# Kernel optimization log

Measured on AMD Instinct MI355X. Metric: run time of the kernel, lower is better.

Reference implementation:

```python
"""One inference step (DEPTH=2 layers) of an interleaved hybrid decoder trunk, run for a prompt group and a sample group that share all weights.

Layer i uses token mixer (i mod 2): even layers use a causal multi-scale pooling mixer (PoolFormer style), odd layers a short gated convolution mixer (LFM2 style).
Every layer is: x += mixer(rmsnorm(x)); x += memory cross-attention(rmsnorm(x), mem K/V); x += squared-ReLU MLP(rmsnorm(x)). One final RMSNorm.

Inputs:
  x_prompt     (BATCH, SEQ, D_MODEL)        new sequences, positions 0..SEQ-1
  x_sample     (DEC_BATCH, DEC_SEQ, D_MODEL) new tokens at positions PAST_LEN..PAST_LEN+DEC_SEQ-1
  state_pool   (N_POOL_LAYERS, DEC_BATCH, POOL_STATE, D_MODEL)  last 15 normalised input rows of each pooling layer
  state_conv   (N_CONV_LAYERS, DEC_BATCH, CONV_STATE, D_CONV)   last 2 gated conv-input rows of each conv layer
  cache_mem_k  (DEPTH, DEC_BATCH, N_MEM, MEM_HEADS, MEM_HEAD_DIM) per-layer memory keys of the sample group
  cache_mem_v  (DEPTH, DEC_BATCH, N_MEM, MEM_HEADS, MEM_HEAD_DIM) per-layer memory values of the sample group
  mem_prompt   (BATCH, N_MEM, D_MODEL)       memory tokens of the prompt group
  weights      stacked per layer / per mixer-layer

Returns the tuple
  (y_prompt        (BATCH, SEQ, D_MODEL),
   y_sample        (DEC_BATCH, DEC_SEQ, D_MODEL),
   new_pool_prompt (N_POOL_LAYERS, BATCH, POOL_STATE, D_MODEL),
   new_conv_prompt (N_CONV_LAYERS, BATCH, CONV_STATE, D_CONV),
   mem_k_prompt    (DEPTH, BATCH, N_MEM, MEM_HEADS, MEM_HEAD_DIM),
   mem_v_prompt    (DEPTH, BATCH, N_MEM, MEM_HEADS, MEM_HEAD_DIM),
   new_pool_sample (N_POOL_LAYERS, DEC_BATCH, POOL_STATE, D_MODEL),
   new_conv_sample (N_CONV_LAYERS, DEC_BATCH, CONV_STATE, D_CONV))
"""
import jax, jax.numpy as jnp
from jax import lax

D_MODEL = 1024
BATCH = 8
SEQ = 2048
DEPTH = 2
DEC_BATCH = 128
DEC_SEQ = 1
PAST_LEN = 16384

N_MIXERS = 2
N_POOL_LAYERS = (DEPTH + N_MIXERS - 1) // N_MIXERS
N_CONV_LAYERS = DEPTH // N_MIXERS
POOL_WINDOWS = (2, 4, 8, 16)
N_POOL_GROUPS = len(POOL_WINDOWS)
POOL_GROUP = D_MODEL // N_POOL_GROUPS
POOL_STATE = max(POOL_WINDOWS) - 1
CONV_WIDTH = 3
CONV_STATE = CONV_WIDTH - 1
D_CONV = D_MODEL
D_FF = 4 * D_MODEL
N_MEM = 256
MEM_HEADS = 4
MEM_HEAD_DIM = D_MODEL // MEM_HEADS
EPS = 1e-6


def rmsnorm(x, g):
    xf = x.astype(jnp.float32)
    y = xf * lax.rsqrt(jnp.mean(xf * xf, axis=-1, keepdims=True) + EPS)
    return (y * g.astype(jnp.float32)).astype(x.dtype)


def pool_mixer(u, prev, start_pos, w_pool, scale):
    """u: (B,T,D) normalised input; prev: (B,POOL_STATE,D) earlier rows (zeros before position 0).
    Group g: mean over trailing window POOL_WINDOWS[g] (count = available positions) minus the token,
    then per-group linear map and per-channel scale."""
    b, t, d = u.shape
    ext = jnp.concatenate([prev, u], axis=1)
    c = jnp.cumsum(ext.astype(jnp.float32), axis=1)
    c = jnp.pad(c, ((0, 0), (1, 0), (0, 0)))
    end = c[:, POOL_STATE + 1:POOL_STATE + 1 + t]
    pos = start_pos + jnp.arange(t)
    means = []
    for g, w in enumerate(POOL_WINDOWS):
        sl = slice(g * POOL_GROUP, (g + 1) * POOL_GROUP)
        begin = c[:, POOL_STATE + 1 - w:POOL_STATE + 1 - w + t, sl]
        cnt = jnp.minimum(pos + 1, w).astype(jnp.float32)[None, :, None]
        means.append((end[..., sl] - begin) / cnt)
    pooled = jnp.concatenate(means, axis=-1) - u.astype(jnp.float32)
    pooled = pooled.reshape(b, t, N_POOL_GROUPS, POOL_GROUP).astype(u.dtype)
    y = jnp.einsum('btgc,gce->btge', pooled, w_pool).reshape(b, t, d)
    return y * scale, ext[:, -POOL_STATE:]


def conv_mixer(u, prev, w_in, w_conv, w_out):
    """y = W_out(B * conv3(C * h)), [B, C, h] = u @ W_in. prev: (B,CONV_STATE,D_CONV) earlier conv inputs."""
    t = u.shape[1]
    bch = jnp.einsum('btd,de->bte', u, w_in)
    gate_b, gate_c, h = jnp.split(bch, 3, axis=-1)
    ext = jnp.concatenate([prev, gate_c * h], axis=1)
    conv = ext[:, 0:t] * w_conv[0]
    for k in range(1, CONV_WIDTH):
        conv = conv + ext[:, k:k + t] * w_conv[k]
    y = jnp.einsum('bte,ed->btd', gate_b * conv, w_out)
    return y, ext[:, -CONV_STATE:]


def mem_kv(mem, g_mem, w_kv):
    b, n, _ = mem.shape
    kv = jnp.einsum('bnd,de->bne', rmsnorm(mem, g_mem), w_kv)
    k, v = jnp.split(kv, 2, axis=-1)
    return (k.reshape(b, n, MEM_HEADS, MEM_HEAD_DIM), v.reshape(b, n, MEM_HEADS, MEM_HEAD_DIM))


def mem_attend(u, k, v, w_q, w_o):
    b, t, d = u.shape
    q = jnp.einsum('btd,de->bte', u, w_q).reshape(b, t, MEM_HEADS, MEM_HEAD_DIM)
    s = jnp.einsum('bthd,bnhd->bhtn', q, k).astype(jnp.float32) * (MEM_HEAD_DIM ** -0.5)
    p = jax.nn.softmax(s, axis=-1).astype(v.dtype)
    o = jnp.einsum('bhtn,bnhd->bthd', p, v).reshape(b, t, d)
    return jnp.einsum('btd,de->bte', o, w_o)


def sq_relu_mlp(u, w_up, w_down):
    h = jax.nn.relu(jnp.einsum('btd,df->btf', u, w_up))
    return jnp.einsum('btf,fd->btd', h * h, w_down)


def trunk(x, pool_prev, conv_prev, mem_k, mem_v, start_pos,
          g_mix, g_attn, g_ffn, g_final, w_pool, pool_scale,
          w_conv_in, w_conv, w_conv_out, w_q, w_o, w_up, w_down):
    new_pool, new_conv = [], []
    for i in range(DEPTH):
        j = i // N_MIXERS
        u = rmsnorm(x, g_mix[i])
        if i % N_MIXERS == 0:
            y, st = pool_mixer(u, pool_prev[j], start_pos, w_pool[j], pool_scale[j])
            new_pool.append(st)
        else:
            y, st = conv_mixer(u, conv_prev[j], w_conv_in[j], w_conv[j], w_conv_out[j])
            new_conv.append(st)
        x = x + y
        x = x + mem_attend(rmsnorm(x, g_attn[i]), mem_k[i], mem_v[i], w_q[i], w_o[i])
        x = x + sq_relu_mlp(rmsnorm(x, g_ffn[i]), w_up[i], w_down[i])
    return rmsnorm(x, g_final), jnp.stack(new_pool), jnp.stack(new_conv)


def setup_inputs(seed: int = 0) -> dict:
    key = jax.random.key(seed)
    ks = jax.random.split(key, 24)
    f32 = jnp.float32
    nrm = lambda k, shape, s: jax.random.normal(k, shape, f32) * s
    gain = lambda k, shape: 1.0 + 0.05 * jax.random.normal(k, shape, f32)
    mem_shape = (DEPTH, DEC_BATCH, N_MEM, MEM_HEADS, MEM_HEAD_DIM)
    return {
        "x_prompt": nrm(ks[0], (BATCH, SEQ, D_MODEL), 1.0),
        "x_sample": nrm(ks[1], (DEC_BATCH, DEC_SEQ, D_MODEL), 1.0),
        "state_pool": nrm(ks[2], (N_POOL_LAYERS, DEC_BATCH, POOL_STATE, D_MODEL), 1.0),
        "state_conv": nrm(ks[3], (N_CONV_LAYERS, DEC_BATCH, CONV_STATE, D_CONV), 1.0),
        "cache_mem_k": nrm(ks[4], mem_shape, 1.0),
        "cache_mem_v": nrm(ks[5], mem_shape, 1.0),
        "mem_prompt": nrm(ks[6], (BATCH, N_MEM, D_MODEL), 1.0),
        "g_mix": gain(ks[7], (DEPTH, D_MODEL)),
        "g_attn": gain(ks[8], (DEPTH, D_MODEL)),
        "g_mem": gain(ks[9], (DEPTH, D_MODEL)),
        "g_ffn": gain(ks[10], (DEPTH, D_MODEL)),
        "g_final": gain(ks[11], (D_MODEL,)),
        "w_pool": nrm(ks[12], (N_POOL_LAYERS, N_POOL_GROUPS, POOL_GROUP, POOL_GROUP), POOL_GROUP ** -0.5),
        "pool_scale": 0.5 + 0.1 * jax.random.normal(ks[13], (N_POOL_LAYERS, D_MODEL), f32),
        "w_conv_in": nrm(ks[14], (N_CONV_LAYERS, D_MODEL, 3 * D_CONV), D_MODEL ** -0.5),
        "w_conv": nrm(ks[15], (N_CONV_LAYERS, CONV_WIDTH, D_CONV), CONV_WIDTH ** -0.5),
        "w_conv_out": nrm(ks[16], (N_CONV_LAYERS, D_CONV, D_MODEL), D_CONV ** -0.5),
        "w_q": nrm(ks[17], (DEPTH, D_MODEL, D_MODEL), D_MODEL ** -0.5),
        "w_kv": nrm(ks[18], (DEPTH, D_MODEL, 2 * D_MODEL), D_MODEL ** -0.5),
        "w_o": nrm(ks[19], (DEPTH, D_MODEL, D_MODEL), D_MODEL ** -0.5),
        "w_up": nrm(ks[20], (DEPTH, D_MODEL, D_FF), D_MODEL ** -0.5),
        "w_down": nrm(ks[21], (DEPTH, D_FF, D_MODEL), D_FF ** -0.5),
    }


def reference(x_prompt, x_sample, state_pool, state_conv, cache_mem_k, cache_mem_v, mem_prompt,
              g_mix, g_attn, g_mem, g_ffn, g_final, w_pool, pool_scale,
              w_conv_in, w_conv, w_conv_out, w_q, w_kv, w_o, w_up, w_down):
    kvs = [mem_kv(mem_prompt, g_mem[i], w_kv[i]) for i in range(DEPTH)]
    mem_k_prompt = jnp.stack([kv[0] for kv in kvs])
    mem_v_prompt = jnp.stack([kv[1] for kv in kvs])
    b = x_prompt.shape[0]
    pool0 = jnp.zeros((N_POOL_LAYERS, b, POOL_STATE, D_MODEL), x_prompt.dtype)
    conv0 = jnp.zeros((N_CONV_LAYERS, b, CONV_STATE, D_CONV), x_prompt.dtype)
    y_prompt, new_pool_prompt, new_conv_prompt = trunk(
        x_prompt, pool0, conv0, mem_k_prompt, mem_v_prompt, 0,
        g_mix, g_attn, g_ffn, g_final, w_pool, pool_scale,
        w_conv_in, w_conv, w_conv_out, w_q, w_o, w_up, w_down)
    y_sample, new_pool_sample, new_conv_sample = trunk(
        x_sample, state_pool, state_conv, cache_mem_k, cache_mem_v, PAST_LEN,
        g_mix, g_attn, g_ffn, g_final, w_pool, pool_scale,
        w_conv_in, w_conv, w_conv_out, w_q, w_o, w_up, w_down)
    return (y_prompt, y_sample, new_pool_prompt, new_conv_prompt, mem_k_prompt, mem_v_prompt,
            new_pool_sample, new_conv_sample)
```

## Files before the change

### kernel.hip

```cpp
#include <hip/hip_runtime.h>
#include <cstdio>
#include <cstdint>

#define DBG_SCALE_MASK 0x00
#define DBGF(k) (((DBG_SCALE_MASK >> (k)) & 1) ? 0.8f : 1.0f)
#ifndef MK_PER_PHASE
#define MK_PER_PHASE 0
#endif

constexpr int D = 1024, BATCH = 8, SEQ = 2048, MP = BATCH * SEQ  , MS = 128  ;
constexpr int NMEM = 256, NH = 4, HD = 256, FF = 4096, MEMROWS = BATCH * NMEM  ;
constexpr float EPS = 1e-6f;
constexpr float QSCALE = 0.0625f * 1.4426950408889634f;

constexpr size_t OY = 0, OYS = 16777216, OPP = 16908288, OCP = 17031168, OMK = 17047552, OMV = 21241856, OPS = 25436160, OCS = 27402240;

#define SWZ_XOR(v, m) __builtin_bit_cast(float, __builtin_amdgcn_ds_swizzle(__builtin_bit_cast(int, (float)(v)), (((m) << 10) | 0x1f)))
__device__ __forceinline__ void swap32(float& a, float& b) { asm volatile("s_nop 1\n\tv_permlane32_swap_b32 %0, %1\n\ts_nop 1" : "+v"(a), "+v"(b)); }
__device__ __forceinline__ float add_x32(float v) { float a = v, b = v; swap32(a, b); return a + b; }
__device__ __forceinline__ float max_x32(float v) { float a = v, b = v; swap32(a, b); return fmaxf(a, b); }
__device__ __forceinline__ float add_x16_x32(float v) { v += SWZ_XOR(v, 16); return add_x32(v); }
__device__ __forceinline__ float max_x16_x32(float v) { v = fmaxf(v, SWZ_XOR(v, 16)); return max_x32(v); }
__device__ __forceinline__ float wave_sum(float v) { v += SWZ_XOR(v, 1); v += SWZ_XOR(v, 2); v += SWZ_XOR(v, 4); v += SWZ_XOR(v, 8); v += SWZ_XOR(v, 16); return add_x32(v); }
__device__ __forceinline__ float wave_max(float v) { v = fmaxf(v, SWZ_XOR(v, 1)); v = fmaxf(v, SWZ_XOR(v, 2)); v = fmaxf(v, SWZ_XOR(v, 4)); v = fmaxf(v, SWZ_XOR(v, 8)); v = fmaxf(v, SWZ_XOR(v, 16)); return max_x32(v); }

namespace pg8 {
#define PG8_LAS __attribute__((address_space(3)))
typedef unsigned short bf16_t;
typedef short bf16x8 __attribute__((ext_vector_type(8)));
typedef float f32x4 __attribute__((ext_vector_type(4)));
typedef float f32x2 __attribute__((ext_vector_type(2)));
typedef unsigned u32x4 __attribute__((ext_vector_type(4)));
typedef unsigned u32x2 __attribute__((ext_vector_type(2)));
constexpr int BM = 256, BK = 64, HALF = 128, HTB = HALF * BK * 2, STAGE_BYTES = 8 * HTB, NXCD = 8, WGM = 8;

__host__ __device__ __forceinline__ int lds_byte(int r, int c) { const int st = (r >> 4) * 2 + (c >> 5), rr = r & 15, cc = c & 31, ob = rr * 64 + cc * 2; return st * 1024 + (ob ^ (((ob >> 9) & 1) << 5)); }
__host__ __device__ __forceinline__ void stage_rc(int b, int& R, int& C) { const int st = b / 1024, sb = b % 1024, swz = sb ^ (((sb >> 9) & 1) << 5); R = (st >> 1) * 16 + swz / 64; C = (st & 1) * 32 + (swz % 64) / 2; }
__host__ __device__ __forceinline__ int perm32(int rho) { const int n = rho >> 4, i = rho & 15; return 8 * (i >> 2) + 4 * n + (i & 3); }

struct Unit { int pm, pn; };
struct Gemm { int lda, ldb, K; };

__device__ __forceinline__ unsigned cvt_pk_bf16(float lo, float hi) { unsigned r; asm volatile("v_cvt_pk_bf16_f32 %0, %1, %2" : "=v"(r) : "v"(lo), "v"(hi)); return r; }

struct StaticOrder {
    int nM, nN, nwg, G, c;
    const char* A; const char* B; size_t astep, bstep, apn;
    __device__ void init(int nM_, int nN_, int G_, int c_, const void* A_, size_t astep_, const void* B_, size_t bstep_, size_t apn_ = 0) {
        nM = nM_; nN = nN_; nwg = nM * nN; G = G_; c = c_; A = (const char*)A_; B = (const char*)B_; astep = astep_; bstep = bstep_; apn = apn_; }
    __device__ bool next(int i, Unit& u) const {
        const long L = (long)i * G + c; if (L >= nwg) return false;
        int wgid = (int)L; { const int q = nwg / NXCD, r = nwg % NXCD, xcd = wgid % NXCD, off = wgid / NXCD; wgid = (xcd < r ? xcd * (q + 1) : r * (q + 1) + (xcd - r) * q) + off; }
        const int nig = WGM * nN, gid = wgid / nig, fm = gid * WGM, gsz = (nM - fm) < WGM ? (nM - fm) : WGM;
        u.pm = fm + ((wgid % nig) % gsz); u.pn = (wgid % nig) / gsz; return true;
    }
    __device__ __forceinline__ const char* aptr(const Unit& u) const { return A + (size_t)u.pm * astep + (size_t)u.pn * apn; }
    __device__ __forceinline__ const char* bptr(const Unit& u) const { return B + (size_t)u.pn * bstep; }
};
struct KvOrder {
    int G, c; const char* A; const char* B;
    __device__ bool next(int i, Unit& u) const { const int L = i * G + c; if (L >= 128) return false; u.pm = L >> 3; u.pn = L & 7; return true; }
    __device__ __forceinline__ const char* aptr(const Unit& u) const { return A + (size_t)u.pm * (256 * 1024 * 2); }
    __device__ __forceinline__ const char* bptr(const Unit& u) const { return B + (size_t)((u.pm >> 3) * 2048 + u.pn * 256) * (1024 * 2); }
};
struct SingleOrder {
    Unit u0; const char* A; const char* B;
    __device__ bool next(int i, Unit& u) const { if (i) return false; u = u0; return true; }
    __device__ __forceinline__ const char* aptr(const Unit&) const { return A; }
    __device__ __forceinline__ const char* bptr(const Unit&) const { return B; }
};


struct EpiRes {
    static constexpr bool PERM = false, AFTER_DRAIN = false;
    const float* base; float* out; bf16_t* xg; const float* gnext; float* ssq; const float* cscale;
    __device__ __forceinline__ void operator()(const f32x4 (&acc)[2][2][4][2], const Unit& u, int wr, int wc, int fr, int fq) const {
        const int col0 = u.pn * BM + wc * 32 + 4 * fq;
        f32x4 gv[2][2], cs[2][2];
#pragma unroll
        for (int bj = 0; bj < 2; ++bj)
#pragma unroll
            for (int n = 0; n < 2; ++n) { gv[bj][n] = *(const f32x4*)(gnext + col0 + bj * HALF + n * 16);
                cs[bj][n] = cscale ? *(const f32x4*)(cscale + col0 + bj * HALF + n * 16) : (f32x4){1.f, 1.f, 1.f, 1.f}; }
#pragma unroll
        for (int ai = 0; ai < 2; ++ai)
#pragma unroll
            for (int m = 0; m < 4; ++m) { const int row = u.pm * BM + ai * HALF + wr * 64 + m * 16 + fr; const size_t off = (size_t)row * D + col0; float ss = 0.f;
#pragma unroll
                for (int bj = 0; bj < 2; ++bj)
#pragma unroll
                    for (int n = 0; n < 2; ++n) { const f32x4 b = *(const f32x4*)(base + off + bj * HALF + n * 16); const f32x4 v = b + acc[ai][bj][m][n] * cs[bj][n];
                        *(f32x4*)(out + off + bj * HALF + n * 16) = v; ss += (v[0] * v[0] + v[1] * v[1]) + (v[2] * v[2] + v[3] * v[3]);
                        const f32x4 w = v * gv[bj][n]; u32x2 p; p.x = cvt_pk_bf16(w[0], w[1]); p.y = cvt_pk_bf16(w[2], w[3]); *(u32x2*)(xg + off + bj * HALF + n * 16) = p; }
                ss = add_x16_x32(ss);
                if (fq == 0) ssq[(size_t)row * 16 + u.pn * 4 + wc] = ss; }
    }
};
__device__ __forceinline__ float rstd_from_ssq16(const float* ssq, int row) {
    const f32x4* sp = (const f32x4*)(ssq + (size_t)row * 16); const f32x4 s = (sp[0] + sp[1]) + (sp[2] + sp[3]);
    return __builtin_amdgcn_rsqf(((s[0] + s[1]) + (s[2] + s[3])) * (1.0f / D) + EPS);
}
template <int MODE> struct EpiRow {
    static constexpr bool PERM = true, AFTER_DRAIN = false;
    bf16_t* O; int ldc; const float* ssq; float scale; bf16_t* O2; float* convout;
    __device__ __forceinline__ void operator()(const f32x4 (&acc)[2][2][4][2], const Unit& u, int wr, int wc, int fr, int fq) const {
        const int colw = wc * 32 + 8 * fq;
#pragma unroll
        for (int ai = 0; ai < 2; ++ai)
#pragma unroll
            for (int m = 0; m < 4; ++m) { const int row = u.pm * BM + ai * HALF + wr * 64 + m * 16 + fr; const float rs = rstd_from_ssq16(ssq, row);
                if (MODE == 2 && u.pn >= 4) {
                    const float r2 = rs * rs; const f32x4 v0 = acc[ai][0][m][0] * acc[ai][1][m][0] * r2, v1 = acc[ai][0][m][1] * acc[ai][1][m][1] * r2;
                    const int ch = (u.pn - 4) * 128 + colw;
                    u32x4 w; w.x = cvt_pk_bf16(v0[0], v0[1]); w.y = cvt_pk_bf16(v0[2], v0[3]); w.z = cvt_pk_bf16(v1[0], v1[1]); w.w = cvt_pk_bf16(v1[2], v1[3]);
                    *(u32x4*)(O2 + (size_t)row * D + ch) = w;
                    const int t = row & (SEQ - 1);
                    if (t >= SEQ - 2) { float* cp = convout + ((size_t)(row >> 11) * 2 + (t - (SEQ - 2))) * D + ch; *(f32x4*)cp = v0; *(f32x4*)(cp + 4) = v1; }
                } else {
                    const float sc = (MODE == 0) ? rs * scale : rs;
#pragma unroll
                    for (int bj = 0; bj < 2; ++bj) { f32x4 v0 = acc[ai][bj][m][0] * sc, v1 = acc[ai][bj][m][1] * sc;
                        if (MODE == 1) {
#pragma unroll
                            for (int j = 0; j < 4; ++j) { const float a = fmaxf(v0[j], 0.f), b = fmaxf(v1[j], 0.f); v0[j] = a * a; v1[j] = b * b; } }
                        u32x4 w; w.x = cvt_pk_bf16(v0[0], v0[1]); w.y = cvt_pk_bf16(v0[2], v0[3]); w.z = cvt_pk_bf16(v1[0], v1[1]); w.w = cvt_pk_bf16(v1[2], v1[3]);
                        *(u32x4*)(O + (size_t)row * ldc + u.pn * BM + bj * HALF + colw) = w; }
                } }
    }
};
struct EpiBf16 {
    static constexpr bool PERM = true, AFTER_DRAIN = false;
    bf16_t* O; int ldc;
    __device__ __forceinline__ void operator()(const f32x4 (&acc)[2][2][4][2], const Unit& u, int wr, int wc, int fr, int fq) const {
        const int colw = u.pn * BM + wc * 32 + 8 * fq;
#pragma unroll
        for (int ai = 0; ai < 2; ++ai)
#pragma unroll
            for (int m = 0; m < 4; ++m) { const int row = u.pm * BM + ai * HALF + wr * 64 + m * 16 + fr;
#pragma unroll
                for (int bj = 0; bj < 2; ++bj) { const f32x4 v0 = acc[ai][bj][m][0], v1 = acc[ai][bj][m][1];
                    u32x4 w; w.x = cvt_pk_bf16(v0[0], v0[1]); w.y = cvt_pk_bf16(v0[2], v0[3]); w.z = cvt_pk_bf16(v1[0], v1[1]); w.w = cvt_pk_bf16(v1[2], v1[3]);
                    *(u32x4*)(O + (size_t)row * ldc + colw + bj * HALF) = w; } }
    }
};
struct EpiKV {
    static constexpr bool PERM = false, AFTER_DRAIN = false;
    float* outk; float* outv; bf16_t* Kb; bf16_t* Vt;
    __device__ __forceinline__ void operator()(const f32x4 (&acc)[2][2][4][2], const Unit& u, int wr, int wc, int fr, int fq) const {
        const int layer = u.pm >> 3; const bool isV = u.pn >= 4; const int col0 = (u.pn & 3) * BM + wc * 32 + 4 * fq;
        float* outp = isV ? outv : outk;
#pragma unroll
        for (int ai = 0; ai < 2; ++ai)
#pragma unroll
            for (int m = 0; m < 4; ++m) { const int rowl = (u.pm & 7) * BM + ai * HALF + wr * 64 + m * 16 + fr; const size_t off = ((size_t)layer * MEMROWS + rowl) * D + col0;
#pragma unroll
                for (int bj = 0; bj < 2; ++bj)
#pragma unroll
                    for (int n = 0; n < 2; ++n) { const f32x4 v = acc[ai][bj][m][n]; *(f32x4*)(outp + off + bj * HALF + n * 16) = v;
                        if (!isV) { u32x2 p; p.x = cvt_pk_bf16(v[0], v[1]); p.y = cvt_pk_bf16(v[2], v[3]); *(u32x2*)(Kb + off + bj * HALF + n * 16) = p; }
                        else { const int b = rowl >> 8, nn = rowl & 255; bf16_t* vp = Vt + ((size_t)(layer * BATCH + b) * D + col0 + bj * HALF + n * 16) * NMEM + nn;
                            const unsigned p0 = cvt_pk_bf16(v[0], v[1]), p1 = cvt_pk_bf16(v[2], v[3]);
                            vp[0] = (bf16_t)(p0 & 0xffffu); vp[NMEM] = (bf16_t)(p0 >> 16); vp[2 * NMEM] = (bf16_t)(p1 & 0xffffu); vp[3 * NMEM] = (bf16_t)(p1 >> 16); } } }
    }
};
struct EpiSoftmax {
    static constexpr bool PERM = true, AFTER_DRAIN = true;
    bf16_t* P;
    __device__ __forceinline__ void operator()(const f32x4 (&)[2][2][4][2], const Unit&, int, int, int, int) const {}
    __device__ __forceinline__ void fused(f32x4 (&acc)[2][2][4][2], const Unit& u, int wr, int wc, int fr, int fq, PG8_LAS unsigned char* lds, int wid, int lane) const {
        PG8_LAS float* Pm = (PG8_LAS float*)lds;
        PG8_LAS float* Ps = (PG8_LAS float*)(lds + 4096);
#pragma unroll
        for (int ai = 0; ai < 2; ++ai)
#pragma unroll
            for (int m = 0; m < 4; ++m) { float mx = -3.0e38f;
#pragma unroll
                for (int bj = 0; bj < 2; ++bj)
#pragma unroll
                    for (int n = 0; n < 2; ++n) { const f32x4 x = acc[ai][bj][m][n]; mx = fmaxf(mx, fmaxf(fmaxf(x[0], x[1]), fmaxf(x[2], x[3]))); }
                mx = max_x16_x32(mx);
                if (fq == 0) Pm[(ai * HALF + wr * 64 + m * 16 + fr) * 4 + wc] = mx; }
        asm volatile("s_waitcnt lgkmcnt(0)" ::: "memory"); __builtin_amdgcn_s_barrier(); asm volatile("" ::: "memory");
#pragma unroll
        for (int ai = 0; ai < 2; ++ai)
#pragma unroll
            for (int m = 0; m < 4; ++m) { const int r = ai * HALF + wr * 64 + m * 16 + fr; const f32x4 q = *(const PG8_LAS f32x4*)(Pm + r * 4);
                const float mx = fmaxf(fmaxf(q[0], q[1]), fmaxf(q[2], q[3])); float s = 0.f;
#pragma unroll
                for (int bj = 0; bj < 2; ++bj)
#pragma unroll
                    for (int n = 0; n < 2; ++n) { f32x4 x = acc[ai][bj][m][n];
#pragma unroll
                        for (int j = 0; j < 4; ++j) { x[j] = __builtin_amdgcn_exp2f(x[j] - mx); s += x[j]; }
                        acc[ai][bj][m][n] = x; }
                s = add_x16_x32(s);
                if (fq == 0) Ps[r * 4 + wc] = s; }
        asm volatile("s_waitcnt lgkmcnt(0)" ::: "memory"); __builtin_amdgcn_s_barrier(); asm volatile("" ::: "memory");
        const int colw = wc * 32 + 8 * fq;
#pragma unroll
        for (int ai = 0; ai < 2; ++ai)
#pragma unroll
            for (int m = 0; m < 4; ++m) { const int r = ai * HALF + wr * 64 + m * 16 + fr; const f32x4 q = *(const PG8_LAS f32x4*)(Ps + r * 4);
                const float inv = __builtin_amdgcn_rcpf((q[0] + q[1]) + (q[2] + q[3]));
#pragma unroll
                for (int bj = 0; bj < 2; ++bj) { const f32x4 v0 = acc[ai][bj][m][0] * inv, v1 = acc[ai][bj][m][1] * inv;
                    u32x4 w; w.x = cvt_pk_bf16(v0[0], v0[1]); w.y = cvt_pk_bf16(v0[2], v0[3]); w.z = cvt_pk_bf16(v1[0], v1[1]); w.w = cvt_pk_bf16(v1[2], v1[3]);
                    *(u32x4*)(P + (size_t)r * 256 + bj * HALF + colw) = w; } }
    }
};

template <class Epi, class Sched, bool ALIGN_EPI>
__device__ __forceinline__ void gemm_phase(PG8_LAS unsigned char* lds, const Gemm g, const Sched& S, const Epi& E, int tid) {
    asm volatile("" : "+v"(tid));
    const int wid = __builtin_amdgcn_readfirstlane(tid >> 6), lane = tid & 63, wr = wid >> 2, wc = wid & 3, fr = lane & 15, fq = lane >> 4;
    const int nt = g.K / BK;
    unsigned voffA[2], voffB[2];
#pragma unroll
    for (int i = 0; i < 2; ++i) { int R, C; stage_rc(tid * 16 + i * 8192, R, C); const int Rb = Epi::PERM ? ((R & ~31) + perm32(R & 31)) : R;
        voffA[i] = (unsigned)(R * g.lda + C) * 2u; voffB[i] = (unsigned)(Rb * g.ldb + C) * 2u; }
    const size_t kstep = (size_t)(BK * 2);
    const size_t hstepA = (size_t)HALF * g.lda * 2, hstepB = (size_t)HALF * g.ldb * 2;
    const unsigned ldsw = (unsigned)wid * 1024u;
    const int aoff = lds_byte(wr * 64 + fr, fq * 8), boff = lds_byte(wc * 32 + fr, fq * 8);
#define PG8_SA(b, h) (((b) * 2 + (h)) * HTB)
#define PG8_SB(b, h) ((4 + (b) * 2 + (h)) * HTB)
#define PG8_STAGE(bufoff, gbase, voff) do { _Pragma("unroll") for (int _i = 0; _i < 2; ++_i) \
        __builtin_amdgcn_global_load_lds((const unsigned*)((const char*)(gbase) + (voff)[_i]), (PG8_LAS unsigned*)(lds + (bufoff) + ldsw + _i * 8192), 16, 0, 0); } while (0)
#define PG8_LDA(dst, b, h) do { _Pragma("unroll") for (int m = 0; m < 4; ++m) _Pragma("unroll") for (int k = 0; k < 2; ++k) dst[m][k] = *(const PG8_LAS bf16x8*)(lds + PG8_SA(b, h) + aoff + m * 2048 + k * 1024); } while (0)
#define PG8_LDB(dst, b, h) do { _Pragma("unroll") for (int n = 0; n < 2; ++n) _Pragma("unroll") for (int k = 0; k < 2; ++k) dst[n][k] = *(const PG8_LAS bf16x8*)(lds + PG8_SB(b, h) + boff + n * 2048 + k * 1024); } while (0)
#define PG8_MMA(ai, bj, At, Bt) do { __builtin_amdgcn_s_setprio(1); _Pragma("unroll") for (int m = 0; m < 4; ++m) _Pragma("unroll") for (int n = 0; n < 2; ++n) _Pragma("unroll") for (int k = 0; k < 2; ++k) \
        acc[ai][bj][m][n] = __builtin_amdgcn_mfma_f32_16x16x32_bf16(Bt[n][k], At[m][k], acc[ai][bj][m][n], 0, 0, 0); __builtin_amdgcn_s_setprio(0); } while (0)
#define PG8_WAIT_V(n) asm volatile("s_waitcnt vmcnt(" #n ")" ::: "memory")
#define PG8_WAIT_L(n) asm volatile("s_waitcnt lgkmcnt(" #n ")" ::: "memory")
#define PG8_BAR __builtin_amdgcn_s_barrier()
#define PG8_SCHED __builtin_amdgcn_sched_barrier(0)
    Unit cur, nxt; int ui = 0;
    if (!S.next(0, cur)) return;
    f32x4 acc[2][2][4][2];
#pragma unroll
    for (int a = 0; a < 2; ++a)
#pragma unroll
        for (int b = 0; b < 2; ++b)
#pragma unroll
            for (int m = 0; m < 4; ++m)
#pragma unroll
                for (int n = 0; n < 2; ++n) acc[a][b][m][n] = (f32x4){0.f, 0.f, 0.f, 0.f};
    bf16x8 At[4][2], B0[2][2], B1[2][2];
    const char* cA = S.aptr(cur); const char* cB = S.bptr(cur);
    PG8_STAGE(PG8_SB(0, 0), cB, voffB); PG8_STAGE(PG8_SB(0, 1), cB + hstepB, voffB); PG8_STAGE(PG8_SA(0, 0), cA, voffA); PG8_STAGE(PG8_SA(0, 1), cA + hstepA, voffA);
    if (wr == 1) PG8_BAR;
    PG8_WAIT_V(2); PG8_BAR;
    PG8_STAGE(PG8_SB(1, 0), cB + kstep, voffB); PG8_STAGE(PG8_SA(1, 0), cA + kstep, voffA); PG8_STAGE(PG8_SB(1, 1), cB + hstepB + kstep, voffB);
    PG8_WAIT_V(6); PG8_BAR;
    for (;;) {
        const bool has_next = S.next(ui + 1, nxt);
        const char* nA = has_next ? S.aptr(nxt) : cA; const char* nB = has_next ? S.bptr(nxt) : cB;
        for (int t = 0; t < nt; t += 2) {
            const bool last = (t == nt - 2);
            const char* a1 = cA + (size_t)(t + 1) * kstep;
            const char* a2 = last ? nA : cA + (size_t)(t + 2) * kstep; const char* b2 = last ? nB : cB + (size_t)(t + 2) * kstep;
            const char* a3 = a2 + kstep; const char* b3 = b2 + kstep;
            PG8_LDB(B0, 0, 0); PG8_LDB(B1, 0, 1); PG8_SCHED; PG8_LDA(At, 0, 0); PG8_STAGE(PG8_SA(1, 1), a1 + hstepA, voffA);
            PG8_WAIT_V(8); PG8_WAIT_L(0); PG8_BAR; PG8_MMA(0, 0, At, B0); PG8_MMA(0, 1, At, B1); PG8_BAR; PG8_SCHED;
            PG8_LDA(At, 0, 1); PG8_STAGE(PG8_SB(0, 0), b2, voffB); PG8_STAGE(PG8_SB(0, 1), b2 + hstepB, voffB); PG8_STAGE(PG8_SA(0, 0), a2, voffA);
            PG8_WAIT_V(8); PG8_WAIT_L(0); PG8_BAR; PG8_MMA(1, 0, At, B0); PG8_MMA(1, 1, At, B1); PG8_BAR; PG8_SCHED;
            PG8_LDB(B0, 1, 0); PG8_LDB(B1, 1, 1); PG8_SCHED; PG8_LDA(At, 1, 0); PG8_STAGE(PG8_SA(0, 1), a2 + hstepA, voffA);
            PG8_WAIT_V(8); PG8_WAIT_L(0); PG8_BAR; PG8_MMA(0, 0, At, B0); PG8_MMA(0, 1, At, B1); PG8_BAR; PG8_SCHED;
            PG8_LDA(At, 1, 1); PG8_STAGE(PG8_SB(1, 0), b3, voffB); PG8_STAGE(PG8_SB(1, 1), b3 + hstepB, voffB); PG8_STAGE(PG8_SA(1, 0), a3, voffA);
            PG8_WAIT_V(8); PG8_WAIT_L(0); PG8_BAR; PG8_MMA(1, 0, At, B0); PG8_MMA(1, 1, At, B1); PG8_BAR; PG8_SCHED;
        }
        if constexpr (ALIGN_EPI) { if (wr == 0) PG8_BAR; }
        if constexpr (!Epi::AFTER_DRAIN) { E(acc, cur, wr, wc, fr, fq); }
        if (!has_next) break;
#pragma unroll
        for (int a = 0; a < 2; ++a)
#pragma unroll
            for (int b = 0; b < 2; ++b)
#pragma unroll
                for (int m = 0; m < 4; ++m)
#pragma unroll
                    for (int n = 0; n < 2; ++n) acc[a][b][m][n] = (f32x4){0.f, 0.f, 0.f, 0.f};
        cur = nxt; cA = nA; cB = nB; ++ui;
        if constexpr (ALIGN_EPI) { if (wr == 1) PG8_BAR; }
    }
    PG8_WAIT_V(0);
    if constexpr (!ALIGN_EPI) { if (wr == 0) PG8_BAR; }
    PG8_BAR;
    if constexpr (Epi::AFTER_DRAIN) { E.fused(acc, cur, wr, wc, fr, fq, lds, wid, lane); }
#undef PG8_SA
#undef PG8_SB
#undef PG8_STAGE
#undef PG8_LDA
#undef PG8_LDB
#undef PG8_MMA
#undef PG8_WAIT_V
#undef PG8_WAIT_L
#undef PG8_BAR
#undef PG8_SCHED
}
}

constexpr int NWAVES = 8, NTHREADS = 512;
constexpr size_t MiB = 1u << 20;
constexpr size_t WS_CTL = 0, CTL_ZERO_BYTES = 64 * 1024;
constexpr size_t WS_WPOOL = 1 * MiB;
constexpr size_t WS_WQ = 2 * MiB;
constexpr size_t WS_WO = 6 * MiB;
constexpr size_t WS_WKV = 10 * MiB;
constexpr size_t WS_WUP = 18 * MiB;
constexpr size_t WS_WDN = 34 * MiB;
constexpr size_t WS_WIN = 50 * MiB;
constexpr size_t WS_WOUT = 56 * MiB;
constexpr size_t WS_MN = 58 * MiB;
constexpr size_t WS_KB = 66 * MiB;
constexpr size_t WS_VT = 74 * MiB;
constexpr size_t WS_SSQ = 82 * MiB;
constexpr size_t WS_SMALL = 84 * MiB;
constexpr size_t WS_X = 96 * MiB;
constexpr size_t WS_XG = 160 * MiB;
constexpr size_t WS_P0 = 192 * MiB;
constexpr size_t WS_O = 224 * MiB;
constexpr size_t WS_CH = 256 * MiB;
constexpr size_t WS_PS = 288 * MiB;
constexpr size_t WS_H = 320 * MiB;
constexpr size_t WS_END = 448 * MiB;
constexpr size_t SS_X = WS_SMALL;
constexpr size_t SS_XG = SS_X + 512 * 1024;
constexpr size_t SS_SSQ = SS_XG + 256 * 1024;
constexpr size_t SS_P0 = SS_SSQ + 32 * 1024;
constexpr size_t SS_O = SS_P0 + 256 * 1024;
constexpr size_t SS_CH = SS_O + 256 * 1024;
constexpr size_t SS_H = SS_CH + 512 * 1024;
static_assert(SS_H + 1024 * 1024 <= WS_X, "sample buffers");
constexpr int CW_BAR = 4096;

constexpr int RING_OFF = 0, RING_BYTES = 131072;
constexpr int LDSCTL_OFF = RING_BYTES, MISC_OFF = LDSCTL_OFF + 320;
constexpr int LDS_BYTES = 147456;

#define GAS __attribute__((address_space(1)))
#define LAS __attribute__((address_space(3)))
typedef unsigned short bf16;
typedef unsigned v4u __attribute__((ext_vector_type(4)));
typedef unsigned v2u __attribute__((ext_vector_type(2)));
typedef float f32x4 __attribute__((ext_vector_type(4)));
typedef short bf16x8 __attribute__((ext_vector_type(8)));
#define LDS_WAIT() asm volatile("s_waitcnt lgkmcnt(0)" ::: "memory")
#define VM_WAIT() asm volatile("s_waitcnt vmcnt(0)" ::: "memory")
__device__ __forceinline__ unsigned f2bf(float f) { unsigned u = __builtin_bit_cast(unsigned, f); return (u + 0x7fffu + ((u >> 16) & 1u)) >> 16; }
__device__ __forceinline__ unsigned pk2(float lo, float hi) { return f2bf(lo) | (f2bf(hi) << 16); }
__device__ __forceinline__ float bf2f(unsigned short h) { return __builtin_bit_cast(float, (unsigned)h << 16); }
__device__ __forceinline__ float bflo(unsigned w) { return __builtin_bit_cast(float, w << 16); }
__device__ __forceinline__ float bfhi(unsigned w) { return __builtin_bit_cast(float, w & 0xffff0000u); }

#define XB_TMO      128
#define XB_XCNT(j)  (256  + 64 * (j))
#define XB_XSUB(j)  (1280 + 64 * (j))
#define XB_XGEN(j)  (2304 + 64 * (j))
#define XB_TOP      3328
#define XB_TOPGEN   3392
#define XCD_BAR_WORDS 3456
#define XB_SPIN_CAP (1u << 18)
__device__ __forceinline__ unsigned xb_ld(unsigned* p)              { return __hip_atomic_load(p, __ATOMIC_RELAXED, __HIP_MEMORY_SCOPE_AGENT); }
__device__ __forceinline__ unsigned xb_add(unsigned* p, unsigned v) { return __hip_atomic_fetch_add(p, v, __ATOMIC_RELAXED, __HIP_MEMORY_SCOPE_AGENT); }
__device__ __forceinline__ unsigned xb_xcc_id() { return (unsigned)__builtin_amdgcn_s_getreg((3 << 11) | 20) & 0xFu; }
#define XB_SPIN(cond, bar) do { unsigned _sp = 0; while (cond) { __builtin_amdgcn_s_sleep(1); \
    if ((++_sp & 255u) == 0u) { if (xb_ld(&(bar)[XB_TMO])) break; if (_sp > XB_SPIN_CAP) { atomicAdd(&(bar)[XB_TMO], 1u); break; } } } } while (0)
struct XcdBarrier { unsigned* bar; unsigned x; volatile LAS unsigned* st; };
__device__ __forceinline__ XcdBarrier xcd_barrier_post(unsigned* bar, volatile LAS unsigned* st) {
    XcdBarrier b; b.bar = bar; b.x = xb_xcc_id(); b.st = st;
    if (threadIdx.x == 0) (void)xb_add(&bar[XB_XCNT(b.x)], 1u);
    return b;
}
__device__ __forceinline__ void xcd_barrier_complete(unsigned* bar, unsigned x, unsigned& nloc, unsigned& nx) {
    const unsigned G = gridDim.x * gridDim.y * gridDim.z;
    unsigned sum, cnt, mine, sp = 0u;
    for (;;) {
        sum = 0u; cnt = 0u; mine = 0u;
#pragma unroll
        for (unsigned j = 0; j < 16; ++j) { const unsigned c = xb_ld(&bar[XB_XCNT(j)]); sum += c; cnt += (c > 0u) ? 1u : 0u; mine = (j == x) ? c : mine; }
        if (sum == G) break;
        __builtin_amdgcn_s_sleep(1);
        if ((++sp & 255u) == 0u) { if (xb_ld(&bar[XB_TMO])) break; if (sp > XB_SPIN_CAP) { atomicAdd(&bar[XB_TMO], 1u); break; } }
    }
    nloc = mine > 0u ? mine : 1u; nx = cnt > 0u ? cnt : 1u;
}
__device__ __forceinline__ void xcd_barrier(const XcdBarrier& b, const int tid) {
    asm volatile("s_waitcnt vmcnt(0)" ::: "memory");
    __syncthreads();
    if (tid == 0) {
        unsigned* bar = b.bar; asm volatile("" : "+s"(bar));
        __builtin_amdgcn_s_waitcnt(0);
        unsigned nloc = b.st[0], nx = b.st[1];
        if (nloc == 0u) { xcd_barrier_complete(bar, b.x, nloc, nx); b.st[0] = nloc; b.st[1] = nx; }
        const unsigned old = xb_add(&bar[XB_XSUB(b.x)], 1u);
        const unsigned gen = old / nloc;
        if (old + 1u == (gen + 1u) * nloc) {
            __builtin_amdgcn_fence(__ATOMIC_RELEASE, "agent");
            asm volatile("s_waitcnt vmcnt(0)" ::: "memory");
            const unsigned og = xb_add(&bar[XB_TOP], 1u);
            const unsigned tg = og / nx;
            if (og + 1u == (tg + 1u) * nx) xb_add(&bar[XB_TOPGEN], 1u);
            else XB_SPIN(xb_ld(&bar[XB_TOPGEN]) == tg, bar);
            __builtin_amdgcn_fence(__ATOMIC_ACQUIRE, "agent");
            xb_add(&bar[XB_XGEN(b.x)], 1u);
            asm volatile("s_waitcnt vmcnt(0)" ::: "memory");
        } else {
            XB_SPIN(xb_ld(&bar[XB_XGEN(b.x)]) == gen, bar);
            __builtin_amdgcn_fence(__ATOMIC_ACQUIRE, "agent");
            asm volatile("s_waitcnt vmcnt(0)" ::: "memory");
        }
    }
    __syncthreads();
}

__device__ __forceinline__ int opq_v(int x) { asm volatile("" : "+v"(x)); return x; }
__device__ __forceinline__ int lane_id_opaque() { int l; asm volatile("v_mbcnt_lo_u32_b32 %0, -1, 0\n\tv_mbcnt_hi_u32_b32 %0, -1, %0" : "=v"(l)); return l; }
struct Args { const float* in[22]; float* out; unsigned char* ws; int ph_lo, ph_hi; };


__device__ __forceinline__ void p0_transpose_item(const float* W, int K, int N, bf16* WT, int k0, int n0, int drow0, LAS float* scr, int lane) {
#pragma unroll 8
    for (int i = 0; i < 32; ++i) { const int kk = 2 * i + (lane >> 5); scr[kk * 33 + (lane & 31)] = W[(size_t)(k0 + kk) * N + n0 + (lane & 31)]; }
    LDS_WAIT(); asm volatile("" ::: "memory");
    const int c = lane & 7;
#pragma unroll
    for (int j = 0; j < 4; ++j) { const int n = (lane >> 3) + 8 * j; const LAS float* s = scr + (8 * c) * 33 + n;
        v4u o; o.x = pk2(s[0 * 33], s[1 * 33]); o.y = pk2(s[2 * 33], s[3 * 33]); o.z = pk2(s[4 * 33], s[5 * 33]); o.w = pk2(s[6 * 33], s[7 * 33]);
        *(GAS v4u*)(WT + (size_t)(drow0 + n) * K + k0 + 8 * c) = o; }
    LDS_WAIT(); asm volatile("" ::: "memory");
}
__device__ __forceinline__ int win_dest_row(int n) {
    if (n < 1024) return n;
    if (n < 2048) { const int ch = n - 1024; return 1024 + (ch >> 7) * 256 + (ch & 127); }
    const int ch = n - 2048; return 1024 + (ch >> 7) * 256 + 128 + (ch & 127);
}

template <int W>
__device__ __forceinline__ void pool_wave(const float* xb  , const LAS float* rs, f32x4 g4, int tA, bf16* pout  , float* poolout  ) {
    f32x4 ring[16]; f32x4 S = {0.f, 0.f, 0.f, 0.f};
#pragma unroll
    for (int i = 16 - W; i < 31; ++i) {
        const int t = tA - 15 + i;
        f32x4 u = {0.f, 0.f, 0.f, 0.f};
        if (t >= 0) { const f32x4 xv = *(const f32x4*)(xb + (size_t)t * D); u = xv * rs[i] * g4; }
        S += u; if (i - W >= 16 - W) S -= ring[(i - W) & 15];
        ring[i & 15] = u;
        if (i >= 15) {
            const int cnt = (t + 1 < W) ? (t + 1) : W; const float ic = 1.0f / (float)cnt;
            const f32x4 p = S * ic - u; v2u o; o.x = pk2(p[0], p[1]); o.y = pk2(p[2], p[3]);
            *(v2u*)(pout + (size_t)t * D) = o;
            if (t >= SEQ - 15) *(f32x4*)(poolout + (size_t)(t - (SEQ - 15)) * D) = u;
        }
    }
}

template <int RT, int CT, class F>
__device__ __forceinline__ void sgemm2(const bf16* A, int lda, int row0, const bf16* Bt, int ldb, const int (&brow)[CT], int K, LAS unsigned char* red, int wave, int lane, const F& f) {
    const int fr = lane & 15, fq = lane >> 4, kw = K >> 3;
    const bf16* ap = A + (size_t)(row0 + fr) * lda + wave * kw + fq * 8;
    const bf16* bp[CT];
#pragma unroll
    for (int ct = 0; ct < CT; ++ct) bp[ct] = Bt + (size_t)(brow[ct] + fr) * ldb + wave * kw + fq * 8;
    f32x4 acc[RT][CT];
#pragma unroll
    for (int rt = 0; rt < RT; ++rt)
#pragma unroll
        for (int ct = 0; ct < CT; ++ct) acc[rt][ct] = (f32x4){0.f, 0.f, 0.f, 0.f};
#pragma unroll 4
    for (int k0 = 0; k0 < kw; k0 += 32) {
        bf16x8 a[RT], b[CT];
#pragma unroll
        for (int rt = 0; rt < RT; ++rt) a[rt] = *(const bf16x8*)(ap + (size_t)rt * 16 * lda + k0);
#pragma unroll
        for (int ct = 0; ct < CT; ++ct) b[ct] = *(const bf16x8*)(bp[ct] + k0);
#pragma unroll
        for (int rt = 0; rt < RT; ++rt)
#pragma unroll
            for (int ct = 0; ct < CT; ++ct) acc[rt][ct] = __builtin_amdgcn_mfma_f32_16x16x32_bf16(b[ct], a[rt], acc[rt][ct], 0, 0, 0);
    }
#pragma unroll
    for (int rt = 0; rt < RT; ++rt)
#pragma unroll
        for (int ct = 0; ct < CT; ++ct) *(LAS f32x4*)(red + ((((wave * RT + rt) * CT + ct) * 64 + lane) << 4)) = acc[rt][ct];
    LDS_WAIT(); __syncthreads();
    if (wave < RT) {
        f32x4 sacc[CT];
#pragma unroll
        for (int ct = 0; ct < CT; ++ct) { f32x4 t = {0.f, 0.f, 0.f, 0.f};
#pragma unroll
            for (int w = 0; w < 8; ++w) t += *(const LAS f32x4*)(red + ((((w * RT + wave) * CT + ct) * 64 + lane) << 4));
            sacc[ct] = t; }
        f(sacc, row0 + 16 * wave + fr, fq);
    }
    __syncthreads();
}
__device__ __forceinline__ float srstd(const float* ssq, int row, int fq) {
    const f32x4* sp = (const f32x4*)(ssq + row * 64 + fq * 16); const f32x4 s = (sp[0] + sp[1]) + (sp[2] + sp[3]); float t = (s[0] + s[1]) + (s[2] + s[3]);
    t = add_x16_x32(t);
    return __builtin_amdgcn_rsqf(t * (1.0f / D) + EPS);
}
__device__ __forceinline__ void s_res_unit(const bf16* A, int lda, const bf16* Bt, int ldb, int K, int u, const float* base, float* xs, bf16* xg, float* ssq, const float* gnext, const float* cscale, LAS unsigned char* red, int wave, int lane) {
    const int ctile = u >> 2; const int brow[1] = {16 * ctile};
    sgemm2<2, 1>(A, lda, 32 * (u & 3), Bt, ldb, brow, K, red, wave, lane, [&](f32x4 (&a)[1], int row, int fq) {
        const int c0 = 16 * ctile + 4 * fq; const size_t off = (size_t)row * D + c0;
        f32x4 cs = {1.f, 1.f, 1.f, 1.f}; if (cscale) cs = *(const f32x4*)(cscale + c0);
        const f32x4 v = *(const f32x4*)(base + off) + a[0] * cs;
        *(f32x4*)(xs + off) = v;
        float ss = (v[0] * v[0] + v[1] * v[1]) + (v[2] * v[2] + v[3] * v[3]);
        ss = add_x16_x32(ss);
        if (fq == 0) ssq[row * 64 + ctile] = ss;
        const f32x4 w = v * *(const f32x4*)(gnext + c0);
        v2u p; p.x = pk2(w[0], w[1]); p.y = pk2(w[2], w[3]); *(v2u*)(xg + off) = p; });
}
__device__ __forceinline__ f32x4 relu2(f32x4 v) {
#pragma unroll
    for (int j = 0; j < 4; ++j) { const float a = fmaxf(v[j], 0.f); v[j] = a * a; }
    return v;
}

constexpr int NPHASES = 16;
__global__ void __launch_bounds__(NTHREADS, 2) mk_fwd(Args args) {
    extern __shared__ __attribute__((aligned(16))) unsigned char lds[];
    LAS unsigned char* L = (LAS unsigned char*)lds;
    volatile LAS unsigned* MISC = (volatile LAS unsigned*)(L + MISC_OFF);
    const int wave0 = __builtin_amdgcn_readfirstlane((int)threadIdx.x >> 6);
    const int G = gridDim.x; const int bx = blockIdx.x; const int vcu = (G % 8 == 0) ? (bx % 8) * (G / 8) + bx / 8 : bx;
    for (int u = threadIdx.x; u < (LDS_BYTES - LDSCTL_OFF) / 4; u += NTHREADS) ((LAS unsigned*)(L + LDSCTL_OFF))[u] = 0u;
    __syncthreads();
#if MK_PER_PHASE
    XcdBarrier bar; bar.bar = nullptr; bar.x = 0; bar.st = nullptr;
#define GRID_BAR() do { } while (0)
#else
    XcdBarrier bar = xcd_barrier_post((unsigned*)(args.ws + WS_CTL) + CW_BAR, MISC + 8);
#define GRID_BAR() xcd_barrier(bar, wave0 * 64 + lane_id_opaque())
#endif
    const int lo = args.ph_lo, hi = args.ph_hi;
#define IN(k) (ph == (k))
#define SEAM(k) do { } while (0)
    const int NGW = G * NWAVES;
#define RELANE const int tid = wave0 * 64 + lane_id_opaque(), lane = tid & 63; (void)tid; (void)lane;
#define KA_PTR(T, off) (*(T const __attribute__((address_space(4)))*)(ka + (off)))
#define PH_BEGIN const int tid = wave0 * 64 + lane_id_opaque(), lane = tid & 63, wave = wave0, gw = vcu * NWAVES + wave; (void)lane; (void)gw; \
    const __attribute__((address_space(4))) char* ka = (const __attribute__((address_space(4))) char*)__builtin_amdgcn_kernarg_segment_ptr(); asm volatile("" : "+s"(ka)); \
    unsigned char* const ws = KA_PTR(unsigned char*, 184); float* const out = KA_PTR(float*, 176); (void)ws; (void)out; \
    const float* const x_prompt = KA_PTR(const float*, 0); const float* const x_sample = KA_PTR(const float*, 8); const float* const state_pool = KA_PTR(const float*, 16); const float* const state_conv = KA_PTR(const float*, 24); \
    const float* const cache_k = KA_PTR(const float*, 32); const float* const cache_v = KA_PTR(const float*, 40); const float* const mem_prompt = KA_PTR(const float*, 48); \
    const float* const g_mix = KA_PTR(const float*, 56); const float* const g_attn = KA_PTR(const float*, 64); const float* const g_mem = KA_PTR(const float*, 72); const float* const g_ffn = KA_PTR(const float*, 80); const float* const g_final = KA_PTR(const float*, 88); \
    const float* const w_pool = KA_PTR(const float*, 96); const float* const pool_scale = KA_PTR(const float*, 104); const float* const w_conv_in = KA_PTR(const float*, 112); const float* const w_conv = KA_PTR(const float*, 120); const float* const w_conv_out = KA_PTR(const float*, 128); \
    const float* const w_q = KA_PTR(const float*, 136); const float* const w_kv = KA_PTR(const float*, 144); const float* const w_o = KA_PTR(const float*, 152); const float* const w_up = KA_PTR(const float*, 160); const float* const w_down = KA_PTR(const float*, 168); \
    (void)x_prompt; (void)x_sample; (void)state_pool; (void)state_conv; (void)cache_k; (void)cache_v; (void)mem_prompt; (void)g_mix; (void)g_attn; (void)g_mem; (void)g_ffn; (void)g_final; (void)w_pool; (void)pool_scale; (void)w_conv_in; (void)w_conv; (void)w_conv_out; (void)w_q; (void)w_kv; (void)w_o; (void)w_up; (void)w_down; \
    bf16* const WPOOL = (bf16*)(ws + WS_WPOOL); bf16* const WQ = (bf16*)(ws + WS_WQ); bf16* const WO = (bf16*)(ws + WS_WO); bf16* const WKV = (bf16*)(ws + WS_WKV); \
    bf16* const WUP = (bf16*)(ws + WS_WUP); bf16* const WDN = (bf16*)(ws + WS_WDN); bf16* const WIN = (bf16*)(ws + WS_WIN); bf16* const WOUT = (bf16*)(ws + WS_WOUT); \
    bf16* const MN = (bf16*)(ws + WS_MN); bf16* const KB = (bf16*)(ws + WS_KB); bf16* const VT = (bf16*)(ws + WS_VT); float* const SSQ = (float*)(ws + WS_SSQ); \
    float* const X = (float*)(ws + WS_X); bf16* const XG = (bf16*)(ws + WS_XG); bf16* const P0 = (bf16*)(ws + WS_P0); bf16* const OB = (bf16*)(ws + WS_O); bf16* const CH = (bf16*)(ws + WS_CH); \
    bf16* const PS = (bf16*)(ws + WS_PS); bf16* const HB = (bf16*)(ws + WS_H); \
    float* const XS = (float*)(ws + SS_X); bf16* const XGS = (bf16*)(ws + SS_XG); float* const SSQS = (float*)(ws + SS_SSQ); bf16* const P0S = (bf16*)(ws + SS_P0); bf16* const OS = (bf16*)(ws + SS_O); \
    float* const CHS = (float*)(ws + SS_CH); bf16* const HS = (bf16*)(ws + SS_H); \
    (void)WPOOL; (void)WQ; (void)WO; (void)WKV; (void)WUP; (void)WDN; (void)WIN; (void)WOUT; (void)MN; (void)KB; (void)VT; (void)SSQ; (void)X; (void)XG; (void)P0; (void)OB; (void)CH; (void)PS; (void)HB; (void)XS; (void)XGS; (void)SSQS; (void)P0S; (void)OS; (void)CHS; (void)HS;

#pragma unroll 1
    for (int ph = lo; ph < hi; ++ph) {
    if (IN(0)) { PH_BEGIN
        LAS float* scr = (LAS float*)(L + RING_OFF + wave * 16384);
        {
            constexpr int I_POOL = 4 * 4 * 8, I_Q = 16 * 32, I_KV = 16 * 64, I_UP = 16 * 128, I_DN = 64 * 32, I_IN = 16 * 96;
            constexpr int NITEMS = I_POOL + 2 * (I_Q + I_KV + I_Q + I_UP + I_DN) + I_IN + I_Q;
            for (int it = gw; it < NITEMS; it += NGW) {
                int r = it;
                if (r < I_POOL) { const int g = r >> 5, rr = r & 31, kb = rr >> 3, nb = rr & 7; p0_transpose_item(w_pool + g * 65536, 256, 256, WPOOL + g * 65536, 64 * kb, 32 * nb, 32 * nb, scr, lane); continue; } r -= I_POOL;
                bool done = false;
#pragma unroll 1
                for (int l = 0; l < 2 && !done; ++l) {
                    if (r < I_Q) { const int kb = r >> 5, nb = r & 31; p0_transpose_item(w_q + (size_t)l * D * D, D, D, WQ + (size_t)l * D * D, 64 * kb, 32 * nb, 32 * nb, scr, lane); done = true; break; } r -= I_Q;
                    if (r < I_KV) { const int kb = r >> 6, nb = r & 63; p0_transpose_item(w_kv + (size_t)l * D * 2048, D, 2048, WKV + (size_t)l * 2048 * D, 64 * kb, 32 * nb, 32 * nb, scr, lane); done = true; break; } r -= I_KV;
                    if (r < I_Q) { const int kb = r >> 5, nb = r & 31; p0_transpose_item(w_o + (size_t)l * D * D, D, D, WO + (size_t)l * D * D, 64 * kb, 32 * nb, 32 * nb, scr, lane); done = true; break; } r -= I_Q;
                    if (r < I_UP) { const int kb = r >> 7, nb = r & 127; p0_transpose_item(w_up + (size_t)l * D * FF, D, FF, WUP + (size_t)l * FF * D, 64 * kb, 32 * nb, 32 * nb, scr, lane); done = true; break; } r -= I_UP;
                    if (r < I_DN) { const int kb = r >> 5, nb = r & 31; p0_transpose_item(w_down + (size_t)l * FF * D, FF, D, WDN + (size_t)l * D * FF, 64 * kb, 32 * nb, 32 * nb, scr, lane); done = true; break; } r -= I_DN;
                }
                if (done) continue;
                if (r < I_IN) { const int kb = r / 96, nb = r % 96; p0_transpose_item(w_conv_in, D, 3072, WIN, 64 * kb, 32 * nb, win_dest_row(32 * nb), scr, lane); continue; } r -= I_IN;
                { const int kb = r >> 5, nb = r & 31; p0_transpose_item(w_conv_out, D, D, WOUT, 64 * kb, 32 * nb, 32 * nb, scr, lane); }
            }
        }
        for (int m = gw; m < MEMROWS; m += NGW) {
            const f32x4* xr = (const f32x4*)(mem_prompt + (size_t)m * D) + lane; f32x4 v[4]; float s = 0.f;
#pragma unroll
            for (int j = 0; j < 4; ++j) { v[j] = xr[64 * j]; s += (v[j][0] * v[j][0] + v[j][1] * v[j][1]) + (v[j][2] * v[j][2] + v[j][3] * v[j][3]); }
            const float rstd = __builtin_amdgcn_rsqf(wave_sum(s) * (1.f / D) + EPS);
#pragma unroll
            for (int l = 0; l < 2; ++l) { v2u* o8 = (v2u*)(MN + ((size_t)l * MEMROWS + m) * D) + lane;
#pragma unroll
                for (int j = 0; j < 4; ++j) { const f32x4 gg = *((const f32x4*)(g_mem + l * D) + lane + 64 * j); const f32x4 w = v[j] * rstd * gg; v2u o; o.x = pk2(w[0], w[1]); o.y = pk2(w[2], w[3]); o8[64 * j] = o; } }
        }
        for (int it = gw; it < MS * 4; it += NGW) {
            const int b = it >> 2, g = it & 3, c4 = g * 256 + lane * 4;
            const f32x4* xr = (const f32x4*)(x_sample + (size_t)b * D) + lane; float s = 0.f;
#pragma unroll
            for (int j = 0; j < 4; ++j) { const f32x4 v = xr[64 * j]; s += (v[0] * v[0] + v[1] * v[1]) + (v[2] * v[2] + v[3] * v[3]); }
            const float rstd = __builtin_amdgcn_rsqf(wave_sum(s) * (1.f / D) + EPS);
            const f32x4 u = *(const f32x4*)(x_sample + (size_t)b * D + c4) * rstd * *(const f32x4*)(g_mix + c4);
            const int W = 2 << g; f32x4 S = u;
            const float* sp = state_pool + (size_t)b * 15 * D + c4;
            float* po = out + OPS + (size_t)b * 15 * D + c4;
            for (int r = 0; r < 15; ++r) { const f32x4 sv = *(const f32x4*)(sp + (size_t)r * D); if (r >= 16 - W) S += sv; if (r >= 1) *(f32x4*)(po + (size_t)(r - 1) * D) = sv; }
            *(f32x4*)(po + (size_t)14 * D) = u;
            const f32x4 p = S * (1.0f / (float)W) - u; v2u o; o.x = pk2(p[0], p[1]); o.y = pk2(p[2], p[3]); *(v2u*)(P0S + (size_t)b * D + c4) = o;
        }
        __syncthreads();
        {
            LAS float* rs = (LAS float*)(L + RING_OFF);
            for (int it = vcu; it < BATCH * (SEQ / 32); it += G) {
                const int b = it >> 6, t0 = (it & 63) * 32;
                for (int r = wave; r < 47; r += NWAVES) { const int t = t0 - 15 + r; float rv = 0.f;
                    if (t >= 0) { const f32x4* xr = (const f32x4*)(x_prompt + ((size_t)b * SEQ + t) * D) + lane; float s = 0.f;
#pragma unroll
                        for (int j = 0; j < 4; ++j) { const f32x4 v = xr[64 * j]; s += (v[0] * v[0] + v[1] * v[1]) + (v[2] * v[2] + v[3] * v[3]); }
                        rv = __builtin_amdgcn_rsqf(wave_sum(s) * (1.f / D) + EPS); }
                    if (lane == 0) rs[r] = rv; }
                LDS_WAIT(); __syncthreads();
                const int g = wave & 3, tA = t0 + (wave >> 2) * 16, c4 = g * 256 + lane * 4;
                const float* xb = x_prompt + (size_t)b * SEQ * D + c4; const f32x4 g4 = *(const f32x4*)(g_mix + c4);
                bf16* pout = P0 + (size_t)b * SEQ * D + c4; float* poolout = out + OPP + (size_t)b * 15 * D + c4;
                const LAS float* rsw = rs + (wave >> 2) * 16;
                if (g == 0) pool_wave<2>(xb, rsw, g4, tA, pout, poolout); else if (g == 1) pool_wave<4>(xb, rsw, g4, tA, pout, poolout);
                else if (g == 2) pool_wave<8>(xb, rsw, g4, tA, pout, poolout); else pool_wave<16>(xb, rsw, g4, tA, pout, poolout);
                __syncthreads();
            }
        }
    }
    SEAM(0);

    if (IN(1)) { PH_BEGIN
        { pg8::Gemm g{D, D, D}; pg8::KvOrder S{G, bx, (const char*)MN, (const char*)WKV};
          pg8::EpiKV E{out + OMK, out + OMV, KB, VT};
          pg8::gemm_phase<pg8::EpiKV, pg8::KvOrder, true>(L + RING_OFF, g, S, E, tid); }
        { pg8::Gemm g{D, 256, 256}; pg8::StaticOrder S; S.init(MP / 256, 4, G, bx, P0, (size_t)256 * D * 2, WPOOL, (size_t)65536 * 2, (size_t)256 * 2);
          pg8::EpiRes E{x_prompt, X, XG, g_attn, SSQ, pool_scale};
          pg8::gemm_phase<pg8::EpiRes, pg8::StaticOrder, true>(L + RING_OFF, g, S, E, tid); }
        { RELANE for (int u = vcu; u < 256; u += G) s_res_unit(P0S + (u >> 6) * 256, D, WPOOL, 256, 256, u, x_sample, XS, XGS, SSQS, g_attn, pool_scale, L + RING_OFF, wave, lane); }
    }
    SEAM(1);

    {
        const int l = (ph >= 7) ? 1 : 0, pb = l ? 10 : 2;
        {
            if (IN(7)) { PH_BEGIN
                { pg8::Gemm g{D, D, D}; pg8::StaticOrder S; S.init(MP / 256, 12, G, bx, XG, (size_t)256 * D * 2, WIN, (size_t)256 * D * 2);
                  pg8::EpiRow<2> E{OB, D, SSQ, 1.f, CH, out + OCP};
                  pg8::gemm_phase<pg8::EpiRow<2>, pg8::StaticOrder, true>(L + RING_OFF, g, S, E, tid); }
                { RELANE
                for (int u = vcu; u < 256; u += G) {
                    if (u < 128) { const int ctile = u >> 1; const int brow[1] = {16 * ctile};
                        sgemm2<4, 1>(XGS, D, 64 * (u & 1), WIN, D, brow, D, L + RING_OFF, wave, lane, [&](f32x4 (&a)[1], int row, int fq) {
                            const float rs = srstd(SSQS, row, fq); const f32x4 v = a[0] * rs; v2u p; p.x = pk2(v[0], v[1]); p.y = pk2(v[2], v[3]);
                            *(v2u*)(OS + (size_t)row * D + 16 * ctile + 4 * fq) = p; }); }
                    else { const int c0 = ((u - 128) >> 1) * 16; const int r0 = 1024 + (c0 >> 7) * 256 + (c0 & 127); const int brow[2] = {r0, r0 + 128};
                        sgemm2<4, 2>(XGS, D, 64 * (u & 1), WIN, D, brow, D, L + RING_OFF, wave, lane, [&](f32x4 (&a)[2], int row, int fq) {
                            const float rs = srstd(SSQS, row, fq); const f32x4 v = a[0] * a[1] * (rs * rs);
                            *(f32x4*)(CHS + (size_t)row * D + c0 + 4 * fq) = v; *(f32x4*)(out + OCS + ((size_t)row * 2 + 1) * D + c0 + 4 * fq) = v; }); }
                }
                }
            }
            SEAM(7);
            if (IN(8)) { PH_BEGIN
                const int gt = vcu * NTHREADS + tid, NT = G * NTHREADS;
                for (int idx = gt; idx < MP * 128; idx += NT) {
                    const int row = idx >> 7, c8 = (idx & 127) * 8, t = row & (SEQ - 1);
                    const v4u gb = *(const v4u*)(OB + (size_t)row * D + c8); const v4u c2 = *(const v4u*)(CH + (size_t)row * D + c8);
                    v4u c1 = {0u, 0u, 0u, 0u}, c0 = {0u, 0u, 0u, 0u};
                    if (t >= 1) c1 = *(const v4u*)(CH + (size_t)(row - 1) * D + c8);
                    if (t >= 2) c0 = *(const v4u*)(CH + (size_t)(row - 2) * D + c8);
                    const f32x4 w0a = *(const f32x4*)(w_conv + c8), w0b = *(const f32x4*)(w_conv + c8 + 4), w1a = *(const f32x4*)(w_conv + D + c8), w1b = *(const f32x4*)(w_conv + D + c8 + 4),
                                w2a = *(const f32x4*)(w_conv + 2 * D + c8), w2b = *(const f32x4*)(w_conv + 2 * D + c8 + 4);
                    v4u o;
#pragma unroll
                    for (int j = 0; j < 4; ++j) { const float wl0 = (j < 2) ? w0a[2 * j] : w0b[2 * j - 4], wh0 = (j < 2) ? w0a[2 * j + 1] : w0b[2 * j - 3];
                        const float wl1 = (j < 2) ? w1a[2 * j] : w1b[2 * j - 4], wh1 = (j < 2) ? w1a[2 * j + 1] : w1b[2 * j - 3];
                        const float wl2 = (j < 2) ? w2a[2 * j] : w2b[2 * j - 4], wh2 = (j < 2) ? w2a[2 * j + 1] : w2b[2 * j - 3];
                        const float lo_ = bflo(gb[j]) * (bflo(c0[j]) * wl0 + bflo(c1[j]) * wl1 + bflo(c2[j]) * wl2);
                        const float hi_ = bfhi(gb[j]) * (bfhi(c0[j]) * wh0 + bfhi(c1[j]) * wh1 + bfhi(c2[j]) * wh2);
                        o[j] = pk2(lo_, hi_); }
                    *(v4u*)(P0 + (size_t)row * D + c8) = o;
                }
                for (int idx = gt; idx < MS * 256; idx += NT) {
                    const int b = idx >> 8, c4 = (idx & 255) * 4;
                    const f32x4 s0 = *(const f32x4*)(state_conv + ((size_t)b * 2 + 0) * D + c4), s1 = *(const f32x4*)(state_conv + ((size_t)b * 2 + 1) * D + c4), chv = *(const f32x4*)(CHS + (size_t)b * D + c4);
                    const f32x4 cv = s0 * *(const f32x4*)(w_conv + c4) + s1 * *(const f32x4*)(w_conv + D + c4) + chv * *(const f32x4*)(w_conv + 2 * D + c4);
                    const v2u gbw = *(const v2u*)(OS + (size_t)b * D + c4);
                    v2u o; o.x = pk2(bflo(gbw.x) * cv[0], bfhi(gbw.x) * cv[1]); o.y = pk2(bflo(gbw.y) * cv[2], bfhi(gbw.y) * cv[3]);
                    *(v2u*)(P0S + (size_t)b * D + c4) = o;
                    *(f32x4*)(out + OCS + ((size_t)b * 2 + 0) * D + c4) = s1;
                }
            }
            SEAM(8);
            if (IN(9)) { PH_BEGIN
                { pg8::Gemm g{D, D, D}; pg8::StaticOrder S; S.init(MP / 256, 4, G, bx, P0, (size_t)256 * D * 2, WOUT, (size_t)256 * D * 2);
                  pg8::EpiRes E{X, X, XG, g_attn + D, SSQ, nullptr};
                  pg8::gemm_phase<pg8::EpiRes, pg8::StaticOrder, true>(L + RING_OFF, g, S, E, tid); }
                { RELANE for (int u = vcu; u < 256; u += G) s_res_unit(P0S, D, WOUT, D, D, u, XS, XS, XGS, SSQS, g_attn + D, nullptr, L + RING_OFF, wave, lane); }
            }
            SEAM(9);
        }
#define LAYER_W const bf16* WQl = WQ + (size_t)l * D * D; const bf16* WOl = WO + (size_t)l * D * D; const bf16* WUPl = WUP + (size_t)l * FF * D; const bf16* WDNl = WDN + (size_t)l * D * FF; (void)WQl; (void)WOl; (void)WUPl; (void)WDNl;
        if (IN(pb)) { PH_BEGIN LAYER_W
            { pg8::Gemm g{D, D, D}; pg8::StaticOrder S; S.init(MP / 256, 4, G, bx, XG, (size_t)256 * D * 2, WQl, (size_t)256 * D * 2);
              pg8::EpiRow<0> E{P0, D, SSQ, QSCALE, nullptr, nullptr};
              pg8::gemm_phase<pg8::EpiRow<0>, pg8::StaticOrder, true>(L + RING_OFF, g, S, E, tid); }
            { RELANE for (int u = vcu; u < 256; u += G) { const int ctile = u >> 2; const int brow[1] = {16 * ctile};
                sgemm2<2, 1>(XGS, D, 32 * (u & 3), WQl, D, brow, D, L + RING_OFF, wave, lane, [&](f32x4 (&a)[1], int row, int fq) {
                    const float rs = srstd(SSQS, row, fq); const f32x4 v = a[0] * (rs * QSCALE); v2u p; p.x = pk2(v[0], v[1]); p.y = pk2(v[2], v[3]);
                    *(v2u*)(P0S + (size_t)row * D + 16 * ctile + 4 * fq) = p; }); } }
        }
        SEAM(pb);
        if (IN(pb + 1)) { PH_BEGIN LAYER_W
            for (int it = bx; it < 256; it += G) {
                const int pm = it >> 2, h = it & 3, b = pm >> 3;
                bf16* Pu = PS + (size_t)it * 65536;
                { pg8::Gemm g{D, D, 256}; pg8::SingleOrder S{{pm, h}, (const char*)(P0 + (size_t)pm * 256 * D + h * 256), (const char*)(KB + ((size_t)l * MEMROWS + b * 256) * D + h * 256)};
                  pg8::EpiSoftmax E{Pu};
                  pg8::gemm_phase<pg8::EpiSoftmax, pg8::SingleOrder, false>(L + RING_OFF, g, S, E, tid); }
                VM_WAIT(); __syncthreads();
                { pg8::Gemm g{256, 256, 256}; pg8::SingleOrder S{{pm, h}, (const char*)Pu, (const char*)(VT + ((size_t)(l * BATCH + b) * D + h * 256) * NMEM)};
                  pg8::EpiBf16 E{OB, D};
                  pg8::gemm_phase<pg8::EpiBf16, pg8::SingleOrder, true>(L + RING_OFF, g, S, E, tid); }
                __syncthreads();
            }
            { RELANE
                LAS float* sc = (LAS float*)(L + RING_OFF);
                LAS float* po = (LAS float*)(L + RING_OFF + 1024);
                for (int it = vcu; it < MS * NH; it += G) {
                    const int b = it >> 2, h = it & 3;
                    const v2u qw = *(const v2u*)(P0S + (size_t)b * D + h * 256 + lane * 4);
                    const f32x4 q4 = {bflo(qw.x), bfhi(qw.x), bflo(qw.y), bfhi(qw.y)};
                    const float* kp = cache_k + (((size_t)l * MS + b) * NMEM + wave * 32) * D + h * 256 + lane * 4;
                    const float* vp = cache_v + (((size_t)l * MS + b) * NMEM + wave * 32) * D + h * 256 + lane * 4;
                    float p[32];
#pragma unroll
                    for (int n = 0; n < 32; ++n) { const f32x4 kv = *(const f32x4*)(kp + (size_t)n * D); p[n] = (q4[0] * kv[0] + q4[1] * kv[1]) + (q4[2] * kv[2] + q4[3] * kv[3]); }
#pragma unroll
                    for (int i = 0; i < 16; ++i) { swap32(p[i], p[i + 16]); p[i] += p[i + 16]; }
                    { const bool b4 = (lane & 16) != 0;
#pragma unroll
                      for (int i = 0; i < 8; ++i) { const float keep = b4 ? p[i + 8] : p[i], send = b4 ? p[i] : p[i + 8]; p[i] = keep + SWZ_XOR(send, 16); } }
                    { const bool b3 = (lane & 8) != 0;
#pragma unroll
                      for (int i = 0; i < 4; ++i) { const float keep = b3 ? p[i + 4] : p[i], send = b3 ? p[i] : p[i + 4]; p[i] = keep + SWZ_XOR(send, 8); } }
                    { const bool b2 = (lane & 4) != 0;
#pragma unroll
                      for (int i = 0; i < 2; ++i) { const float keep = b2 ? p[i + 2] : p[i], send = b2 ? p[i] : p[i + 2]; p[i] = keep + SWZ_XOR(send, 4); } }
                    { const bool b1 = (lane & 2) != 0; const float keep = b1 ? p[1] : p[0], send = b1 ? p[0] : p[1]; p[0] = keep + SWZ_XOR(send, 2); }
                    p[0] += SWZ_XOR(p[0], 1);
                    if ((lane & 1) == 0) sc[wave * 32 + (lane >> 1)] = p[0];
                    LDS_WAIT(); __syncthreads();
                    float mx = -3.0e38f, sm = 0.f; f32x4 sv = *(const LAS f32x4*)(sc + lane * 4);
                    mx = fmaxf(fmaxf(sv[0], sv[1]), fmaxf(sv[2], sv[3]));
                    mx = wave_max(mx);
#pragma unroll
                    for (int j = 0; j < 4; ++j) sm += __builtin_amdgcn_exp2f(sv[j] - mx);
                    sm = wave_sum(sm);
                    f32x4 acc = {0.f, 0.f, 0.f, 0.f};
#pragma unroll 8
                    for (int n = 0; n < 32; ++n) { const float p = __builtin_amdgcn_exp2f(sc[wave * 32 + n] - mx); const f32x4 vv = *(const f32x4*)(vp + (size_t)n * D); acc += vv * p; }
                    *(LAS f32x4*)(po + wave * 256 + lane * 4) = acc;
                    LDS_WAIT(); __syncthreads();
                    if (tid < 256) { float o = 0.f;
#pragma unroll
                        for (int w = 0; w < 8; ++w) o += po[w * 256 + tid];
                        OS[(size_t)b * D + h * 256 + tid] = (bf16)f2bf(o / sm); }
                    __syncthreads();
                }
            }
        }
        SEAM(pb + 1);
        if (IN(pb + 2)) { PH_BEGIN LAYER_W
            { pg8::Gemm g{D, D, D}; pg8::StaticOrder S; S.init(MP / 256, 4, G, bx, OB, (size_t)256 * D * 2, WOl, (size_t)256 * D * 2);
              pg8::EpiRes E{X, X, XG, g_ffn + l * D, SSQ, nullptr};
              pg8::gemm_phase<pg8::EpiRes, pg8::StaticOrder, true>(L + RING_OFF, g, S, E, tid); }
            { RELANE for (int u = vcu; u < 256; u += G) s_res_unit(OS, D, WOl, D, D, u, XS, XS, XGS, SSQS, g_ffn + l * D, nullptr, L + RING_OFF, wave, lane); }
        }
        SEAM(pb + 2);
        if (IN(pb + 3)) { PH_BEGIN LAYER_W
            { pg8::Gemm g{D, D, D}; pg8::StaticOrder S; S.init(MP / 256, 16, G, bx, XG, (size_t)256 * D * 2, WUPl, (size_t)256 * D * 2);
              pg8::EpiRow<1> E{HB, FF, SSQ, 1.f, nullptr, nullptr};
              pg8::gemm_phase<pg8::EpiRow<1>, pg8::StaticOrder, true>(L + RING_OFF, g, S, E, tid); }
            { RELANE for (int u = vcu; u < 256; u += G) { const int cp = u >> 1; const int brow[2] = {32 * cp, 32 * cp + 16};
                sgemm2<4, 2>(XGS, D, 64 * (u & 1), WUPl, D, brow, D, L + RING_OFF, wave, lane, [&](f32x4 (&a)[2], int row, int fq) {
                    const float rs = srstd(SSQS, row, fq); const f32x4 v0 = relu2(a[0] * rs), v1 = relu2(a[1] * rs);
                    v2u p0, p1; p0.x = pk2(v0[0], v0[1]); p0.y = pk2(v0[2], v0[3]); p1.x = pk2(v1[0], v1[1]); p1.y = pk2(v1[2], v1[3]);
                    bf16* op = HS + (size_t)row * FF + 32 * cp + 4 * fq; *(v2u*)op = p0; *(v2u*)(op + 16) = p1; }); } }
        }
        SEAM(pb + 3);
        if (IN(pb + 4)) { PH_BEGIN LAYER_W
            const float* gn = (l == 0) ? (g_mix + D) : g_final;
            float* xo = (l == 0) ? X : (out + OY); float* xso = (l == 0) ? XS : (out + OYS);
            { pg8::Gemm g{FF, FF, FF}; pg8::StaticOrder S; S.init(MP / 256, 4, G, bx, HB, (size_t)256 * FF * 2, WDNl, (size_t)256 * FF * 2);
              pg8::EpiRes E{X, xo, XG, gn, SSQ, nullptr};
              pg8::gemm_phase<pg8::EpiRes, pg8::StaticOrder, true>(L + RING_OFF, g, S, E, tid); }
            { RELANE for (int u = vcu; u < 256; u += G) s_res_unit(HS, FF, WDNl, FF, FF, u, XS, xso, XGS, SSQS, gn, nullptr, L + RING_OFF, wave, lane); }
        }
        SEAM(pb + 4);
    }
    if (IN(15)) { PH_BEGIN
        for (int m = gw; m < MP + MS; m += NGW) {
            float rs; float* yr;
            if (m < MP) { const float v = (lane < 16) ? SSQ[(size_t)m * 16 + lane] : 0.f; rs = __builtin_amdgcn_rsqf(wave_sum(v) * (1.f / D) + EPS); yr = out + OY + (size_t)m * D; }
            else { const int r = m - MP; const float v = SSQS[r * 64 + lane]; rs = __builtin_amdgcn_rsqf(wave_sum(v) * (1.f / D) + EPS); yr = out + OYS + (size_t)r * D; }
            f32x4* yp = (f32x4*)yr + lane;
#pragma unroll
            for (int j = 0; j < 4; ++j) { const f32x4 gg = *((const f32x4*)g_final + lane + 64 * j); yp[64 * j] = yp[64 * j] * (rs * DBGF(m < MP ? 0 : 1)) * gg; }
        }
    }
#if defined(DBG_SCALE_MASK)
    if (IN(15)) { PH_BEGIN
        __syncthreads();
        const size_t obeg[9] = {OY, OYS, OPP, OCP, OMK, OMV, OPS, OCS, 27664384};
        const size_t gt = (size_t)vcu * NTHREADS + tid, NT = (size_t)G * NTHREADS;
#pragma unroll 1
        for (int k = 2; k < 8; ++k) if ((DBG_SCALE_MASK >> k) & 1) for (size_t i = obeg[k] + gt; i < obeg[k + 1]; i += NT) out[i] *= 0.8f;
    }
#endif
    if (ph + 1 < hi) GRID_BAR();
    }
#undef IN
#undef SEAM
#undef GRID_BAR
}

extern "C" void kernel_launch(void* const* d_in, const int* in_sizes, int n_in, void* d_out, int out_size, void* d_ws, size_t ws_size, hipStream_t stream) {
    static int grid = 0;
    if (grid == 0) {
        if (n_in != 22 || ws_size < WS_END) { fprintf(stderr, "kernel_launch: unexpected inputs (n_in %d, ws %zu)\n", n_in, ws_size); grid = -1; return; }
        int dev = 0, cus = 0, per_cu = 0;
        if (hipGetDevice(&dev) != hipSuccess || hipDeviceGetAttribute(&cus, hipDeviceAttributeMultiprocessorCount, dev) != hipSuccess) { grid = -1; return; }
        if (hipFuncSetAttribute((const void*)mk_fwd, hipFuncAttributeMaxDynamicSharedMemorySize, LDS_BYTES) != hipSuccess) { fprintf(stderr, "kernel_launch: hipFuncSetAttribute failed\n"); grid = -1; return; }
        if (hipOccupancyMaxActiveBlocksPerMultiprocessor(&per_cu, (const void*)mk_fwd, NTHREADS, LDS_BYTES) != hipSuccess || per_cu < 1)
            fprintf(stderr, "kernel_launch: note: occupancy query reports %d workgroups per CU\n", per_cu);
        (void)hipGetLastError();
        grid = cus;
    }
    if (grid < 0) return;
    (void)hipMemsetAsync((char*)d_ws + WS_CTL, 0, CTL_ZERO_BYTES, stream);
    Args a{};
    for (int i = 0; i < 22; ++i) a.in[i] = (const float*)d_in[i];
    a.out = (float*)d_out; a.ws = (unsigned char*)d_ws;
#if MK_PER_PHASE
    for (int p = 0; p < NPHASES; ++p) { a.ph_lo = p; a.ph_hi = p + 1; hipLaunchKernelGGL(mk_fwd, dim3(grid), dim3(NTHREADS), LDS_BYTES, stream, a); }
#else
    a.ph_lo = 0; a.ph_hi = NPHASES; hipLaunchKernelGGL(mk_fwd, dim3(grid), dim3(NTHREADS), LDS_BYTES, stream, a);
#endif
}
```

Before: 1.468 ms.

## Keep residual stream in bf16 and fold RMSNorm gains into weights

Replaces the fp32 residual buffer plus separate gain-scaled bf16 copy with a single bf16 residual buffer that serves as both the residual and the GEMM input. The RMSNorm gains are folded into the transposed Q, up and conv-in weights at prep time, so epilogues no longer multiply by gains. The final pass reads the bf16 residual and writes the normalised fp32 output. This roughly halves residual read/write traffic in every residual epilogue, at the cost of rounding the residual stream to bf16 between sublayers. The pool GEMM is also remapped onto half the blocks when the grid has 256 blocks.

```diff
diff --git a/kernel.hip b/kernel.hip
--- a/kernel.hip
+++ b/kernel.hip
@@ -71,27 +71,30 @@
 };
 
 
-struct EpiRes {
-    static constexpr bool PERM = false, AFTER_DRAIN = false;
-    const float* base; float* out; bf16_t* xg; const float* gnext; float* ssq; const float* cscale;
+template <bool BASE32> struct EpiRes {
+    static constexpr bool PERM = true, AFTER_DRAIN = false;
+    const float* base32; bf16_t* x16; float* ssq; const float* cscale;
     __device__ __forceinline__ void operator()(const f32x4 (&acc)[2][2][4][2], const Unit& u, int wr, int wc, int fr, int fq) const {
-        const int col0 = u.pn * BM + wc * 32 + 4 * fq;
-        f32x4 gv[2][2], cs[2][2];
+        const int col0 = u.pn * BM + wc * 32 + 8 * fq;
+        f32x4 cs[2][2];
 #pragma unroll
         for (int bj = 0; bj < 2; ++bj)
 #pragma unroll
-            for (int n = 0; n < 2; ++n) { gv[bj][n] = *(const f32x4*)(gnext + col0 + bj * HALF + n * 16);
-                cs[bj][n] = cscale ? *(const f32x4*)(cscale + col0 + bj * HALF + n * 16) : (f32x4){1.f, 1.f, 1.f, 1.f}; }
+            for (int n = 0; n < 2; ++n) cs[bj][n] = cscale ? *(const f32x4*)(cscale + col0 + bj * HALF + n * 4) : (f32x4){1.f, 1.f, 1.f, 1.f};
 #pragma unroll
         for (int ai = 0; ai < 2; ++ai)
 #pragma unroll
             for (int m = 0; m < 4; ++m) { const int row = u.pm * BM + ai * HALF + wr * 64 + m * 16 + fr; const size_t off = (size_t)row * D + col0; float ss = 0.f;
 #pragma unroll
-                for (int bj = 0; bj < 2; ++bj)
-#pragma unroll
-                    for (int n = 0; n < 2; ++n) { const f32x4 b = *(const f32x4*)(base + off + bj * HALF + n * 16); const f32x4 v = b + acc[ai][bj][m][n] * cs[bj][n];
-                        *(f32x4*)(out + off + bj * HALF + n * 16) = v; ss += (v[0] * v[0] + v[1] * v[1]) + (v[2] * v[2] + v[3] * v[3]);
-                        const f32x4 w = v * gv[bj][n]; u32x2 p; p.x = cvt_pk_bf16(w[0], w[1]); p.y = cvt_pk_bf16(w[2], w[3]); *(u32x2*)(xg + off + bj * HALF + n * 16) = p; }
+                for (int bj = 0; bj < 2; ++bj) { f32x4 b0, b1;
+                    if (BASE32) { b0 = *(const f32x4*)(base32 + off + bj * HALF); b1 = *(const f32x4*)(base32 + off + bj * HALF + 4); }
+                    else { const u32x4 w = *(const u32x4*)(x16 + off + bj * HALF);
+                        b0 = (f32x4){__builtin_bit_cast(float, w.x << 16), __builtin_bit_cast(float, w.x & 0xffff0000u), __builtin_bit_cast(float, w.y << 16), __builtin_bit_cast(float, w.y & 0xffff0000u)};
+                        b1 = (f32x4){__builtin_bit_cast(float, w.z << 16), __builtin_bit_cast(float, w.z & 0xffff0000u), __builtin_bit_cast(float, w.w << 16), __builtin_bit_cast(float, w.w & 0xffff0000u)}; }
+                    const f32x4 v0 = b0 + acc[ai][bj][m][0] * cs[bj][0], v1 = b1 + acc[ai][bj][m][1] * cs[bj][1];
+                    ss += ((v0[0] * v0[0] + v0[1] * v0[1]) + (v0[2] * v0[2] + v0[3] * v0[3])) + ((v1[0] * v1[0] + v1[1] * v1[1]) + (v1[2] * v1[2] + v1[3] * v1[3]));
+                    u32x4 o; o.x = cvt_pk_bf16(v0[0], v0[1]); o.y = cvt_pk_bf16(v0[2], v0[3]); o.z = cvt_pk_bf16(v1[0], v1[1]); o.w = cvt_pk_bf16(v1[2], v1[3]);
+                    *(u32x4*)(x16 + off + bj * HALF) = o; }
                 ss = add_x16_x32(ss);
                 if (fq == 0) ssq[(size_t)row * 16 + u.pn * 4 + wc] = ss; }
     }
@@ -270,7 +273,7 @@
             PG8_WAIT_V(8); PG8_WAIT_L(0); PG8_BAR; PG8_MMA(1, 0, At, B0); PG8_MMA(1, 1, At, B1); PG8_BAR; PG8_SCHED;
         }
         if constexpr (ALIGN_EPI) { if (wr == 0) PG8_BAR; }
-        if constexpr (!Epi::AFTER_DRAIN) { E(acc, cur, wr, wc, fr, fq); }
+        if constexpr (!Epi::AFTER_DRAIN) { int l2 = lane; asm volatile("" : "+v"(l2)); E(acc, cur, wr, wc, l2 & 15, l2 >> 4); }
         if (!has_next) break;
 #pragma unroll
         for (int a = 0; a < 2; ++a)
@@ -286,7 +289,7 @@
     PG8_WAIT_V(0);
     if constexpr (!ALIGN_EPI) { if (wr == 0) PG8_BAR; }
     PG8_BAR;
-    if constexpr (Epi::AFTER_DRAIN) { E.fused(acc, cur, wr, wc, fr, fq, lds, wid, lane); }
+    if constexpr (Epi::AFTER_DRAIN) { int l2 = lane; asm volatile("" : "+v"(l2)); E.fused(acc, cur, wr, wc, l2 & 15, l2 >> 4, lds, wid, l2); }
 #undef PG8_SA
 #undef PG8_SB
 #undef PG8_STAGE
@@ -419,9 +422,9 @@
 struct Args { const float* in[22]; float* out; unsigned char* ws; int ph_lo, ph_hi; };
 
 
-__device__ __forceinline__ void p0_transpose_item(const float* W, int K, int N, bf16* WT, int k0, int n0, int drow0, LAS float* scr, int lane) {
+__device__ __forceinline__ void p0_transpose_item(const float* W, int K, int N, bf16* WT, int k0, int n0, int drow0, LAS float* scr, int lane, const float* gk = nullptr) {
 #pragma unroll 8
-    for (int i = 0; i < 32; ++i) { const int kk = 2 * i + (lane >> 5); scr[kk * 33 + (lane & 31)] = W[(size_t)(k0 + kk) * N + n0 + (lane & 31)]; }
+    for (int i = 0; i < 32; ++i) { const int kk = 2 * i + (lane >> 5); const float gg = gk ? gk[k0 + kk] : 1.f; scr[kk * 33 + (lane & 31)] = W[(size_t)(k0 + kk) * N + n0 + (lane & 31)] * gg; }
     LDS_WAIT(); asm volatile("" ::: "memory");
     const int c = lane & 7;
 #pragma unroll
@@ -500,18 +503,17 @@
     t = add_x16_x32(t);
     return __builtin_amdgcn_rsqf(t * (1.0f / D) + EPS);
 }
-__device__ __forceinline__ void s_res_unit(const bf16* A, int lda, const bf16* Bt, int ldb, int K, int u, const float* base, float* xs, bf16* xg, float* ssq, const float* gnext, const float* cscale, LAS unsigned char* red, int wave, int lane) {
+__device__ __forceinline__ void s_res_unit(const bf16* A, int lda, const bf16* Bt, int ldb, int K, int u, const float* base32, bf16* xs16, float* ssq, const float* cscale, LAS unsigned char* red, int wave, int lane) {
     const int ctile = u >> 2; const int brow[1] = {16 * ctile};
     sgemm2<2, 1>(A, lda, 32 * (u & 3), Bt, ldb, brow, K, red, wave, lane, [&](f32x4 (&a)[1], int row, int fq) {
         const int c0 = 16 * ctile + 4 * fq; const size_t off = (size_t)row * D + c0;
         f32x4 cs = {1.f, 1.f, 1.f, 1.f}; if (cscale) cs = *(const f32x4*)(cscale + c0);
-        const f32x4 v = *(const f32x4*)(base + off) + a[0] * cs;
-        *(f32x4*)(xs + off) = v;
+        f32x4 b; if (base32) b = *(const f32x4*)(base32 + off); else { const v2u w = *(const v2u*)(xs16 + off); b = (f32x4){bflo(w.x), bfhi(w.x), bflo(w.y), bfhi(w.y)}; }
+        const f32x4 v = b + a[0] * cs;
         float ss = (v[0] * v[0] + v[1] * v[1]) + (v[2] * v[2] + v[3] * v[3]);
         ss = add_x16_x32(ss);
         if (fq == 0) ssq[row * 64 + ctile] = ss;
-        const f32x4 w = v * *(const f32x4*)(gnext + c0);
-        v2u p; p.x = pk2(w[0], w[1]); p.y = pk2(w[2], w[3]); *(v2u*)(xg + off) = p; });
+        v2u p; p.x = pk2(v[0], v[1]); p.y = pk2(v[2], v[3]); *(v2u*)(xs16 + off) = p; });
 }
 __device__ __forceinline__ f32x4 relu2(f32x4 v) {
 #pragma unroll
@@ -553,11 +555,11 @@
     bf16* const WPOOL = (bf16*)(ws + WS_WPOOL); bf16* const WQ = (bf16*)(ws + WS_WQ); bf16* const WO = (bf16*)(ws + WS_WO); bf16* const WKV = (bf16*)(ws + WS_WKV); \
     bf16* const WUP = (bf16*)(ws + WS_WUP); bf16* const WDN = (bf16*)(ws + WS_WDN); bf16* const WIN = (bf16*)(ws + WS_WIN); bf16* const WOUT = (bf16*)(ws + WS_WOUT); \
     bf16* const MN = (bf16*)(ws + WS_MN); bf16* const KB = (bf16*)(ws + WS_KB); bf16* const VT = (bf16*)(ws + WS_VT); float* const SSQ = (float*)(ws + WS_SSQ); \
-    float* const X = (float*)(ws + WS_X); bf16* const XG = (bf16*)(ws + WS_XG); bf16* const P0 = (bf16*)(ws + WS_P0); bf16* const OB = (bf16*)(ws + WS_O); bf16* const CH = (bf16*)(ws + WS_CH); \
+    bf16* const X16 = (bf16*)(ws + WS_X); bf16* const P0 = (bf16*)(ws + WS_P0); bf16* const OB = (bf16*)(ws + WS_O); bf16* const CH = (bf16*)(ws + WS_CH); \
     bf16* const PS = (bf16*)(ws + WS_PS); bf16* const HB = (bf16*)(ws + WS_H); \
-    float* const XS = (float*)(ws + SS_X); bf16* const XGS = (bf16*)(ws + SS_XG); float* const SSQS = (float*)(ws + SS_SSQ); bf16* const P0S = (bf16*)(ws + SS_P0); bf16* const OS = (bf16*)(ws + SS_O); \
+    bf16* const XS16 = (bf16*)(ws + SS_X); float* const SSQS = (float*)(ws + SS_SSQ); bf16* const P0S = (bf16*)(ws + SS_P0); bf16* const OS = (bf16*)(ws + SS_O); \
     float* const CHS = (float*)(ws + SS_CH); bf16* const HS = (bf16*)(ws + SS_H); \
-    (void)WPOOL; (void)WQ; (void)WO; (void)WKV; (void)WUP; (void)WDN; (void)WIN; (void)WOUT; (void)MN; (void)KB; (void)VT; (void)SSQ; (void)X; (void)XG; (void)P0; (void)OB; (void)CH; (void)PS; (void)HB; (void)XS; (void)XGS; (void)SSQS; (void)P0S; (void)OS; (void)CHS; (void)HS;
+    (void)WPOOL; (void)WQ; (void)WO; (void)WKV; (void)WUP; (void)WDN; (void)WIN; (void)WOUT; (void)MN; (void)KB; (void)VT; (void)SSQ; (void)X16; (void)P0; (void)OB; (void)CH; (void)PS; (void)HB; (void)XS16; (void)SSQS; (void)P0S; (void)OS; (void)CHS; (void)HS;
 
 #pragma unroll 1
     for (int ph = lo; ph < hi; ++ph) {
@@ -572,14 +574,14 @@
                 bool done = false;
 #pragma unroll 1
                 for (int l = 0; l < 2 && !done; ++l) {
-                    if (r < I_Q) { const int kb = r >> 5, nb = r & 31; p0_transpose_item(w_q + (size_t)l * D * D, D, D, WQ + (size_t)l * D * D, 64 * kb, 32 * nb, 32 * nb, scr, lane); done = true; break; } r -= I_Q;
+                    if (r < I_Q) { const int kb = r >> 5, nb = r & 31; p0_transpose_item(w_q + (size_t)l * D * D, D, D, WQ + (size_t)l * D * D, 64 * kb, 32 * nb, 32 * nb, scr, lane, g_attn + l * D); done = true; break; } r -= I_Q;
                     if (r < I_KV) { const int kb = r >> 6, nb = r & 63; p0_transpose_item(w_kv + (size_t)l * D * 2048, D, 2048, WKV + (size_t)l * 2048 * D, 64 * kb, 32 * nb, 32 * nb, scr, lane); done = true; break; } r -= I_KV;
                     if (r < I_Q) { const int kb = r >> 5, nb = r & 31; p0_transpose_item(w_o + (size_t)l * D * D, D, D, WO + (size_t)l * D * D, 64 * kb, 32 * nb, 32 * nb, scr, lane); done = true; break; } r -= I_Q;
-                    if (r < I_UP) { const int kb = r >> 7, nb = r & 127; p0_transpose_item(w_up + (size_t)l * D * FF, D, FF, WUP + (size_t)l * FF * D, 64 * kb, 32 * nb, 32 * nb, scr, lane); done = true; break; } r -= I_UP;
+                    if (r < I_UP) { const int kb = r >> 7, nb = r & 127; p0_transpose_item(w_up + (size_t)l * D * FF, D, FF, WUP + (size_t)l * FF * D, 64 * kb, 32 * nb, 32 * nb, scr, lane, g_ffn + l * D); done = true; break; } r -= I_UP;
                     if (r < I_DN) { const int kb = r >> 5, nb = r & 31; p0_transpose_item(w_down + (size_t)l * FF * D, FF, D, WDN + (size_t)l * D * FF, 64 * kb, 32 * nb, 32 * nb, scr, lane); done = true; break; } r -= I_DN;
                 }
                 if (done) continue;
-                if (r < I_IN) { const int kb = r / 96, nb = r % 96; p0_transpose_item(w_conv_in, D, 3072, WIN, 64 * kb, 32 * nb, win_dest_row(32 * nb), scr, lane); continue; } r -= I_IN;
+                if (r < I_IN) { const int kb = r / 96, nb = r % 96; p0_transpose_item(w_conv_in, D, 3072, WIN, 64 * kb, 32 * nb, win_dest_row(32 * nb), scr, lane, g_mix + D); continue; } r -= I_IN;
                 { const int kb = r >> 5, nb = r & 31; p0_transpose_item(w_conv_out, D, D, WOUT, 64 * kb, 32 * nb, 32 * nb, scr, lane); }
             }
         }
@@ -635,10 +637,12 @@
         { pg8::Gemm g{D, D, D}; pg8::KvOrder S{G, bx, (const char*)MN, (const char*)WKV};
           pg8::EpiKV E{out + OMK, out + OMV, KB, VT};
           pg8::gemm_phase<pg8::EpiKV, pg8::KvOrder, true>(L + RING_OFF, g, S, E, tid); }
-        { pg8::Gemm g{D, 256, 256}; pg8::StaticOrder S; S.init(MP / 256, 4, G, bx, P0, (size_t)256 * D * 2, WPOOL, (size_t)65536 * 2, (size_t)256 * 2);
-          pg8::EpiRes E{x_prompt, X, XG, g_attn, SSQ, pool_scale};
-          pg8::gemm_phase<pg8::EpiRes, pg8::StaticOrder, true>(L + RING_OFF, g, S, E, tid); }
-        { RELANE for (int u = vcu; u < 256; u += G) s_res_unit(P0S + (u >> 6) * 256, D, WPOOL, 256, 256, u, x_sample, XS, XGS, SSQS, g_attn, pool_scale, L + RING_OFF, wave, lane); }
+        { pg8::Gemm g{D, 256, 256}; pg8::StaticOrder S;
+          if (G == 256) S.init(MP / 256, 4, 128, bx >= 128 ? bx - 128 : 1 << 20, P0, (size_t)256 * D * 2, WPOOL, (size_t)65536 * 2, (size_t)256 * 2);
+          else S.init(MP / 256, 4, G, bx, P0, (size_t)256 * D * 2, WPOOL, (size_t)65536 * 2, (size_t)256 * 2);
+          pg8::EpiRes<true> E{x_prompt, X16, SSQ, pool_scale};
+          pg8::gemm_phase<pg8::EpiRes<true>, pg8::StaticOrder, true>(L + RING_OFF, g, S, E, tid); }
+        { RELANE for (int u = vcu; u < 256; u += G) s_res_unit(P0S + (u >> 6) * 256, D, WPOOL, 256, 256, u, x_sample, XS16, SSQS, pool_scale, L + RING_OFF, wave, lane); }
     }
     SEAM(1);
 
@@ -646,17 +650,17 @@
         const int l = (ph >= 7) ? 1 : 0, pb = l ? 10 : 2;
         {
             if (IN(7)) { PH_BEGIN
-                { pg8::Gemm g{D, D, D}; pg8::StaticOrder S; S.init(MP / 256, 12, G, bx, XG, (size_t)256 * D * 2, WIN, (size_t)256 * D * 2);
+                { pg8::Gemm g{D, D, D}; pg8::StaticOrder S; S.init(MP / 256, 12, G, bx, X16, (size_t)256 * D * 2, WIN, (size_t)256 * D * 2);
                   pg8::EpiRow<2> E{OB, D, SSQ, 1.f, CH, out + OCP};
                   pg8::gemm_phase<pg8::EpiRow<2>, pg8::StaticOrder, true>(L + RING_OFF, g, S, E, tid); }
                 { RELANE
                 for (int u = vcu; u < 256; u += G) {
                     if (u < 128) { const int ctile = u >> 1; const int brow[1] = {16 * ctile};
-                        sgemm2<4, 1>(XGS, D, 64 * (u & 1), WIN, D, brow, D, L + RING_OFF, wave, lane, [&](f32x4 (&a)[1], int row, int fq) {
+                        sgemm2<4, 1>(XS16, D, 64 * (u & 1), WIN, D, brow, D, L + RING_OFF, wave, lane, [&](f32x4 (&a)[1], int row, int fq) {
                             const float rs = srstd(SSQS, row, fq); const f32x4 v = a[0] * rs; v2u p; p.x = pk2(v[0], v[1]); p.y = pk2(v[2], v[3]);
                             *(v2u*)(OS + (size_t)row * D + 16 * ctile + 4 * fq) = p; }); }
                     else { const int c0 = ((u - 128) >> 1) * 16; const int r0 = 1024 + (c0 >> 7) * 256 + (c0 & 127); const int brow[2] = {r0, r0 + 128};
-                        sgemm2<4, 2>(XGS, D, 64 * (u & 1), WIN, D, brow, D, L + RING_OFF, wave, lane, [&](f32x4 (&a)[2], int row, int fq) {
+                        sgemm2<4, 2>(XS16, D, 64 * (u & 1), WIN, D, brow, D, L + RING_OFF, wave, lane, [&](f32x4 (&a)[2], int row, int fq) {
                             const float rs = srstd(SSQS, row, fq); const f32x4 v = a[0] * a[1] * (rs * rs);
                             *(f32x4*)(CHS + (size_t)row * D + c0 + 4 * fq) = v; *(f32x4*)(out + OCS + ((size_t)row * 2 + 1) * D + c0 + 4 * fq) = v; }); }
                 }
@@ -696,19 +700,19 @@
             SEAM(8);
             if (IN(9)) { PH_BEGIN
                 { pg8::Gemm g{D, D, D}; pg8::StaticOrder S; S.init(MP / 256, 4, G, bx, P0, (size_t)256 * D * 2, WOUT, (size_t)256 * D * 2);
-                  pg8::EpiRes E{X, X, XG, g_attn + D, SSQ, nullptr};
-                  pg8::gemm_phase<pg8::EpiRes, pg8::StaticOrder, true>(L + RING_OFF, g, S, E, tid); }
-                { RELANE for (int u = vcu; u < 256; u += G) s_res_unit(P0S, D, WOUT, D, D, u, XS, XS, XGS, SSQS, g_attn + D, nullptr, L + RING_OFF, wave, lane); }
+                  pg8::EpiRes<false> E{nullptr, X16, SSQ, nullptr};
+                  pg8::gemm_phase<pg8::EpiRes<false>, pg8::StaticOrder, true>(L + RING_OFF, g, S, E, tid); }
+                { RELANE for (int u = vcu; u < 256; u += G) s_res_unit(P0S, D, WOUT, D, D, u, nullptr, XS16, SSQS, nullptr, L + RING_OFF, wave, lane); }
             }
             SEAM(9);
         }
 #define LAYER_W const bf16* WQl = WQ + (size_t)l * D * D; const bf16* WOl = WO + (size_t)l * D * D; const bf16* WUPl = WUP + (size_t)l * FF * D; const bf16* WDNl = WDN + (size_t)l * D * FF; (void)WQl; (void)WOl; (void)WUPl; (void)WDNl;
         if (IN(pb)) { PH_BEGIN LAYER_W
-            { pg8::Gemm g{D, D, D}; pg8::StaticOrder S; S.init(MP / 256, 4, G, bx, XG, (size_t)256 * D * 2, WQl, (size_t)256 * D * 2);
+            { pg8::Gemm g{D, D, D}; pg8::StaticOrder S; S.init(MP / 256, 4, G, bx, X16, (size_t)256 * D * 2, WQl, (size_t)256 * D * 2);
               pg8::EpiRow<0> E{P0, D, SSQ, QSCALE, nullptr, nullptr};
               pg8::gemm_phase<pg8::EpiRow<0>, pg8::StaticOrder, true>(L + RING_OFF, g, S, E, tid); }
             { RELANE for (int u = vcu; u < 256; u += G) { const int ctile = u >> 2; const int brow[1] = {16 * ctile};
-                sgemm2<2, 1>(XGS, D, 32 * (u & 3), WQl, D, brow, D, L + RING_OFF, wave, lane, [&](f32x4 (&a)[1], int row, int fq) {
+                sgemm2<2, 1>(XS16, D, 32 * (u & 3), WQl, D, brow, D, L + RING_OFF, wave, lane, [&](f32x4 (&a)[1], int row, int fq) {
                     const float rs = srstd(SSQS, row, fq); const f32x4 v = a[0] * (rs * QSCALE); v2u p; p.x = pk2(v[0], v[1]); p.y = pk2(v[2], v[3]);
                     *(v2u*)(P0S + (size_t)row * D + 16 * ctile + 4 * fq) = p; }); } }
         }
@@ -775,40 +779,39 @@
         SEAM(pb + 1);
         if (IN(pb + 2)) { PH_BEGIN LAYER_W
             { pg8::Gemm g{D, D, D}; pg8::StaticOrder S; S.init(MP / 256, 4, G, bx, OB, (size_t)256 * D * 2, WOl, (size_t)256 * D * 2);
-              pg8::EpiRes E{X, X, XG, g_ffn + l * D, SSQ, nullptr};
-              pg8::gemm_phase<pg8::EpiRes, pg8::StaticOrder, true>(L + RING_OFF, g, S, E, tid); }
-            { RELANE for (int u = vcu; u < 256; u += G) s_res_unit(OS, D, WOl, D, D, u, XS, XS, XGS, SSQS, g_ffn + l * D, nullptr, L + RING_OFF, wave, lane); }
+              pg8::EpiRes<false> E{nullptr, X16, SSQ, nullptr};
+              pg8::gemm_phase<pg8::EpiRes<false>, pg8::StaticOrder, true>(L + RING_OFF, g, S, E, tid); }
+            { RELANE for (int u = vcu; u < 256; u += G) s_res_unit(OS, D, WOl, D, D, u, nullptr, XS16, SSQS, nullptr, L + RING_OFF, wave, lane); }
         }
         SEAM(pb + 2);
         if (IN(pb + 3)) { PH_BEGIN LAYER_W
-            { pg8::Gemm g{D, D, D}; pg8::StaticOrder S; S.init(MP / 256, 16, G, bx, XG, (size_t)256 * D * 2, WUPl, (size_t)256 * D * 2);
+            { pg8::Gemm g{D, D, D}; pg8::StaticOrder S; S.init(MP / 256, 16, G, bx, X16, (size_t)256 * D * 2, WUPl, (size_t)256 * D * 2);
               pg8::EpiRow<1> E{HB, FF, SSQ, 1.f, nullptr, nullptr};
               pg8::gemm_phase<pg8::EpiRow<1>, pg8::StaticOrder, true>(L + RING_OFF, g, S, E, tid); }
             { RELANE for (int u = vcu; u < 256; u += G) { const int cp = u >> 1; const int brow[2] = {32 * cp, 32 * cp + 16};
-                sgemm2<4, 2>(XGS, D, 64 * (u & 1), WUPl, D, brow, D, L + RING_OFF, wave, lane, [&](f32x4 (&a)[2], int row, int fq) {
+                sgemm2<4, 2>(XS16, D, 64 * (u & 1), WUPl, D, brow, D, L + RING_OFF, wave, lane, [&](f32x4 (&a)[2], int row, int fq) {
                     const float rs = srstd(SSQS, row, fq); const f32x4 v0 = relu2(a[0] * rs), v1 = relu2(a[1] * rs);
                     v2u p0, p1; p0.x = pk2(v0[0], v0[1]); p0.y = pk2(v0[2], v0[3]); p1.x = pk2(v1[0], v1[1]); p1.y = pk2(v1[2], v1[3]);
                     bf16* op = HS + (size_t)row * FF + 32 * cp + 4 * fq; *(v2u*)op = p0; *(v2u*)(op + 16) = p1; }); } }
         }
         SEAM(pb + 3);
         if (IN(pb + 4)) { PH_BEGIN LAYER_W
-            const float* gn = (l == 0) ? (g_mix + D) : g_final;
-            float* xo = (l == 0) ? X : (out + OY); float* xso = (l == 0) ? XS : (out + OYS);
             { pg8::Gemm g{FF, FF, FF}; pg8::StaticOrder S; S.init(MP / 256, 4, G, bx, HB, (size_t)256 * FF * 2, WDNl, (size_t)256 * FF * 2);
-              pg8::EpiRes E{X, xo, XG, gn, SSQ, nullptr};
-              pg8::gemm_phase<pg8::EpiRes, pg8::StaticOrder, true>(L + RING_OFF, g, S, E, tid); }
-            { RELANE for (int u = vcu; u < 256; u += G) s_res_unit(HS, FF, WDNl, FF, FF, u, XS, xso, XGS, SSQS, gn, nullptr, L + RING_OFF, wave, lane); }
+              pg8::EpiRes<false> E{nullptr, X16, SSQ, nullptr};
+              pg8::gemm_phase<pg8::EpiRes<false>, pg8::StaticOrder, true>(L + RING_OFF, g, S, E, tid); }
+            { RELANE for (int u = vcu; u < 256; u += G) s_res_unit(HS, FF, WDNl, FF, FF, u, nullptr, XS16, SSQS, nullptr, L + RING_OFF, wave, lane); }
         }
         SEAM(pb + 4);
     }
     if (IN(15)) { PH_BEGIN
         for (int m = gw; m < MP + MS; m += NGW) {
-            float rs; float* yr;
-            if (m < MP) { const float v = (lane < 16) ? SSQ[(size_t)m * 16 + lane] : 0.f; rs = __builtin_amdgcn_rsqf(wave_sum(v) * (1.f / D) + EPS); yr = out + OY + (size_t)m * D; }
-            else { const int r = m - MP; const float v = SSQS[r * 64 + lane]; rs = __builtin_amdgcn_rsqf(wave_sum(v) * (1.f / D) + EPS); yr = out + OYS + (size_t)r * D; }
-            f32x4* yp = (f32x4*)yr + lane;
-#pragma unroll
-            for (int j = 0; j < 4; ++j) { const f32x4 gg = *((const f32x4*)g_final + lane + 64 * j); yp[64 * j] = yp[64 * j] * (rs * DBGF(m < MP ? 0 : 1)) * gg; }
+            float rs; float* yr; const bf16* xr;
+            if (m < MP) { const float v = (lane < 16) ? SSQ[(size_t)m * 16 + lane] : 0.f; rs = __builtin_amdgcn_rsqf(wave_sum(v) * (1.f / D) + EPS); yr = out + OY + (size_t)m * D; xr = X16 + (size_t)m * D; }
+            else { const int r = m - MP; const float v = SSQS[r * 64 + lane]; rs = __builtin_amdgcn_rsqf(wave_sum(v) * (1.f / D) + EPS); yr = out + OYS + (size_t)r * D; xr = XS16 + (size_t)r * D; }
+#pragma unroll
+            for (int j = 0; j < 2; ++j) { const v4u w = *((const v4u*)xr + lane + 64 * j); const f32x4 g0 = *((const f32x4*)g_final + 2 * (lane + 64 * j)), g1 = *((const f32x4*)g_final + 2 * (lane + 64 * j) + 1);
+                const f32x4 x0 = {bflo(w.x), bfhi(w.x), bflo(w.y), bfhi(w.y)}, x1 = {bflo(w.z), bfhi(w.z), bflo(w.w), bfhi(w.w)};
+                f32x4* yp = (f32x4*)yr + 2 * (lane + 64 * j); yp[0] = x0 * rs * g0; yp[1] = x1 * rs * g1; }
         }
     }
 #if defined(DBG_SCALE_MASK)
```

After: 1.310 ms. 10.8% less time.
